# Performance work log

Measured on AMD Instinct MI355X. Metric: run time of the kernel, lower is better.

Reference implementation:

```python
"""One inference step of a hybrid diffusion / flow-matching backbone (4 interleaved layers).

Layer l uses token mixer (l mod 4): 0 = windowed GQA with per-head sink and 2-D axial rotary,
1 = chunked gMLP spatial gating, 2 = short gated convolution, 3 = FNet Fourier mixing.
Every layer is followed by a gated ConvFFN. Pre-RMSNorm + adaLN (shift, scale, gate) on every
sub-layer, plain residual adds, one final RMSNorm. Context tokens form an un-noised prefix
that runs through the same weights, modulated by c_ctx, and only reads context tokens.

Inputs:
  x_prompt (BATCH, SEQ, D_MODEL)          context tokens of group (i)
  x_sample (DEC_BATCH, DEC_SEQ, D_MODEL)  noisy latent tokens of group (ii), grid width GRID_W
  cache_k, cache_v (DEC_BATCH, N_ATTN, PAST_LEN, N_KV_HEADS, HEAD_DIM)  cached context keys/values
  c (DEC_BATCH, D_MODEL)                  conditioning vectors of group (ii)
  c_ctx (D_MODEL,)                        learned context modulation vector
  followed by the weights.
Output tuple:
  (y_prompt (BATCH, SEQ, D_MODEL),
   y_sample (DEC_BATCH, DEC_SEQ, D_MODEL),
   new_cache_k (BATCH, N_ATTN, SEQ, N_KV_HEADS, HEAD_DIM),
   new_cache_v (BATCH, N_ATTN, SEQ, N_KV_HEADS, HEAD_DIM))
"""
import jax, jax.numpy as jnp
from jax import lax

D_MODEL = 1024
BATCH = 32
SEQ = 256
DEPTH = 4
DEC_BATCH = 2
DEC_SEQ = 2048
PAST_LEN = 512

GRID_W = 64
N_MIXERS = 4
N_ATTN = (DEPTH + 3) // 4
N_SGU = (DEPTH + 2) // 4
N_SCONV = (DEPTH + 1) // 4
N_FOURIER = DEPTH // 4
N_HEADS = 16
N_KV_HEADS = 4
HEAD_DIM = 64
Q_PER_KV = N_HEADS // N_KV_HEADS
WINDOW = 128
BLOCK = 128
ROPE_THETA = 10000.0
SGU_CHUNK = 128
SGU_GROUPS = 8
SGU_GROUP_DIM = D_MODEL // SGU_GROUPS
FOURIER_GROUPS = 8
FOURIER_GROUP_DIM = D_MODEL // FOURIER_GROUPS
CONV_W = 3
D_FF = 2816
EPS = 1e-6
NEG_BIG = -1e30


def rms_norm(x, g):
    xf = x.astype(jnp.float32)
    y = xf * lax.rsqrt(jnp.mean(xf * xf, axis=-1, keepdims=True) + EPS)
    return (y * g.astype(jnp.float32)).astype(x.dtype)


def layer_norm(x, g):
    xf = x.astype(jnp.float32)
    mu = jnp.mean(xf, axis=-1, keepdims=True)
    xc = xf - mu
    y = xc * lax.rsqrt(jnp.mean(xc * xc, axis=-1, keepdims=True) + EPS)
    return (y * g.astype(jnp.float32)).astype(x.dtype)


def modulate(x, g, shift, scale):
    return rms_norm(x, g) * (1 + scale) + shift


def conv3_centred(x, w):
    xp = jnp.pad(x, ((0, 0), (1, 1), (0, 0)))
    return xp[:, :-2] * w[0] + xp[:, 1:-1] * w[1] + xp[:, 2:] * w[2]


def _rotate(x, pos):
    half = x.shape[-1] // 2
    inv = ROPE_THETA ** (-jnp.arange(half, dtype=jnp.float32) / half)
    ang = pos.astype(jnp.float32)[:, None] * inv[None, :]
    cos = jnp.cos(ang)[None, :, None, :]
    sin = jnp.sin(ang)[None, :, None, :]
    x1 = x[..., :half].astype(jnp.float32)
    x2 = x[..., half:].astype(jnp.float32)
    return jnp.concatenate([x1 * cos - x2 * sin, x2 * cos + x1 * sin], axis=-1).astype(x.dtype)


def axial_rope(x):
    t = jnp.arange(x.shape[1])
    row, col = t // GRID_W, t % GRID_W
    h = x.shape[-1] // 2
    return jnp.concatenate([_rotate(x[..., :h], row), _rotate(x[..., h:], col)], axis=-1)


def split_qkv(h, wqkv):
    B, T, _ = h.shape
    qkv = h @ wqkv
    nq, nk = N_HEADS * HEAD_DIM, N_KV_HEADS * HEAD_DIM
    q = qkv[..., :nq].reshape(B, T, N_HEADS, HEAD_DIM)
    k = qkv[..., nq:nq + nk].reshape(B, T, N_KV_HEADS, HEAD_DIM)
    v = qkv[..., nq + nk:].reshape(B, T, N_KV_HEADS, HEAD_DIM)
    return q, k, v


def context_attention(q, k, v, sink):
    B, S = q.shape[:2]
    nq = S // BLOCK
    qb = q.reshape(B, nq, BLOCK, N_KV_HEADS, Q_PER_KV, HEAD_DIM).transpose(1, 0, 2, 3, 4, 5)
    sink_l = sink.astype(jnp.float32).reshape(N_KV_HEADS, Q_PER_KV)[None, :, :, None, None]
    scale = HEAD_DIM ** -0.5

    def one_block(qblk):
        s = jnp.einsum('bqkgd,bskd->bkgqs', qblk, k).astype(jnp.float32) * scale
        s = jnp.concatenate([s, jnp.broadcast_to(sink_l, s.shape[:-1] + (1,))], axis=-1)
        p = jax.nn.softmax(s, axis=-1)[..., :-1].astype(v.dtype)
        return jnp.einsum('bkgqs,bskd->bqkgd', p, v)

    o = lax.map(one_block, qb)
    return o.transpose(1, 0, 2, 3, 4, 5).reshape(B, S, N_HEADS * HEAD_DIM)


def latent_attention(q, k, v, ck, cv, sink):
    B, T = q.shape[:2]
    nb = T // BLOCK
    P = ck.shape[1]
    L = 3 * BLOCK
    qb = q.reshape(B, nb, BLOCK, N_KV_HEADS, Q_PER_KV, HEAD_DIM)

    def band(x):
        xp = jnp.pad(x, ((0, 0), (BLOCK, BLOCK), (0, 0), (0, 0)))
        xp = xp.reshape(B, nb + 2, BLOCK, N_KV_HEADS, HEAD_DIM)
        return jnp.concatenate([xp[:, :-2], xp[:, 1:-1], xp[:, 2:]], axis=2)

    kb, vb = band(k), band(v)
    qpos = jnp.arange(nb)[:, None] * BLOCK + jnp.arange(BLOCK)[None, :]
    kpos = jnp.arange(nb)[:, None] * BLOCK - BLOCK + jnp.arange(L)[None, :]
    rel = kpos[:, None, :] - qpos[:, :, None]
    valid = (jnp.abs(rel) <= WINDOW) & (kpos[:, None, :] >= 0) & (kpos[:, None, :] < T)
    scale = HEAD_DIM ** -0.5
    s_loc = jnp.einsum('bnqkgd,bnskd->bnkgqs', qb, kb).astype(jnp.float32) * scale
    s_loc = jnp.where(valid[None, :, None, None], s_loc, NEG_BIG)
    s_ctx = jnp.einsum('bnqkgd,bskd->bnkgqs', qb, ck).astype(jnp.float32) * scale
    sink_l = sink.astype(jnp.float32).reshape(N_KV_HEADS, Q_PER_KV)[None, None, :, :, None, None]
    s = jnp.concatenate([s_loc, s_ctx, jnp.broadcast_to(sink_l, s_loc.shape[:-1] + (1,))], axis=-1)
    p = jax.nn.softmax(s, axis=-1)
    p_loc = p[..., :L].astype(v.dtype)
    p_ctx = p[..., L:L + P].astype(v.dtype)
    o = (jnp.einsum('bnkgqs,bnskd->bnqkgd', p_loc, vb)
         + jnp.einsum('bnkgqs,bskd->bnqkgd', p_ctx, cv))
    return o.reshape(B, T, N_HEADS * HEAD_DIM)


def attn_mixer_context(h, wqkv, wo, sink):
    q, k, v = split_qkv(h, wqkv)
    return context_attention(q, k, v, sink) @ wo, k, v


def attn_mixer_latent(h, ck, cv, wqkv, wo, sink):
    q, k, v = split_qkv(h, wqkv)
    q, k = axial_rope(q), axial_rope(k)
    return latent_attention(q, k, v, ck, cv, sink) @ wo


def sgu_mixer(h, w_in, ln_g, w_s, b_s, w_out):
    B, T, _ = h.shape
    z = jax.nn.gelu(h @ w_in)
    u, v = z[..., :D_MODEL], z[..., D_MODEL:]
    v = layer_norm(v, ln_g)
    n = T // SGU_CHUNK
    vc = v.reshape(B, n, SGU_CHUNK, SGU_GROUPS, SGU_GROUP_DIM)
    mixed = jnp.einsum('gpr,bnrgc->bnpgc', w_s, vc) + b_s.T[None, None, :, :, None]
    return (u * mixed.reshape(B, T, D_MODEL)) @ w_out


def short_conv_mixer(h, w_in, conv_w, w_out):
    p = h @ w_in
    b, cg, xin = p[..., :D_MODEL], p[..., D_MODEL:2 * D_MODEL], p[..., 2 * D_MODEL:]
    y = conv3_centred(cg * xin, conv_w)
    return (b * y) @ w_out


def fourier_mixer(h, w_out):
    B, T, _ = h.shape
    hg = h.astype(jnp.float32).reshape(B, T, FOURIER_GROUPS, FOURIER_GROUP_DIM)
    f = jnp.fft.fft2(hg, axes=(1, 3), norm='ortho').real
    return f.reshape(B, T, D_MODEL).astype(h.dtype) @ w_out


def conv_ffn(h, w_up, conv_w, w_down):
    a = conv3_centred(h @ w_up, conv_w)
    g, u = a[..., :D_FF], a[..., D_FF:]
    return (jax.nn.silu(g) * u) @ w_down


def setup_inputs(seed: int = 0) -> dict:
    key = jax.random.key(seed)
    ks = jax.random.split(key, 32)
    D = D_MODEL
    qkv_out = (N_HEADS + 2 * N_KV_HEADS) * HEAD_DIM

    def nrm(k, shape, scale):
        return jax.random.normal(k, shape, jnp.float32) * scale

    return {
        'x_prompt': nrm(ks[0], (BATCH, SEQ, D), 1.0),
        'x_sample': nrm(ks[1], (DEC_BATCH, DEC_SEQ, D), 1.0),
        'cache_k': nrm(ks[2], (DEC_BATCH, N_ATTN, PAST_LEN, N_KV_HEADS, HEAD_DIM), 1.0),
        'cache_v': nrm(ks[3], (DEC_BATCH, N_ATTN, PAST_LEN, N_KV_HEADS, HEAD_DIM), 1.0),
        'c': nrm(ks[4], (DEC_BATCH, D), 1.0),
        'c_ctx': nrm(ks[5], (D,), 1.0),
        'ada_w': nrm(ks[6], (DEPTH, D, 6 * D), 0.5 * D ** -0.5),
        'ada_b': nrm(ks[7], (DEPTH, 6 * D), 0.02),
        'norm_mix_g': 1.0 + nrm(ks[8], (DEPTH, D), 0.02),
        'norm_ffn_g': 1.0 + nrm(ks[9], (DEPTH, D), 0.02),
        'final_g': 1.0 + nrm(ks[10], (D,), 0.02),
        'attn_wqkv': nrm(ks[11], (N_ATTN, D, qkv_out), D ** -0.5),
        'attn_wo': nrm(ks[12], (N_ATTN, N_HEADS * HEAD_DIM, D), (N_HEADS * HEAD_DIM) ** -0.5),
        'attn_sink': nrm(ks[13], (N_ATTN, N_HEADS), 0.5),
        'sgu_w_in': nrm(ks[14], (N_SGU, D, 2 * D), D ** -0.5),
        'sgu_ln_g': 1.0 + nrm(ks[15], (N_SGU, D), 0.02),
        'sgu_w_s': nrm(ks[16], (N_SGU, SGU_GROUPS, SGU_CHUNK, SGU_CHUNK), SGU_CHUNK ** -0.5),
        'sgu_b_s': 1.0 + nrm(ks[17], (N_SGU, SGU_GROUPS, SGU_CHUNK), 0.02),
        'sgu_w_out': nrm(ks[18], (N_SGU, D, D), D ** -0.5),
        'sc_w_in': nrm(ks[19], (N_SCONV, D, 3 * D), D ** -0.5),
        'sc_conv': nrm(ks[20], (N_SCONV, CONV_W, D), CONV_W ** -0.5),
        'sc_w_out': nrm(ks[21], (N_SCONV, D, D), D ** -0.5),
        'fn_w_out': nrm(ks[22], (N_FOURIER, D, D), D ** -0.5),
        'ffn_w_up': nrm(ks[23], (DEPTH, D, 2 * D_FF), D ** -0.5),
        'ffn_conv': nrm(ks[24], (DEPTH, CONV_W, 2 * D_FF), CONV_W ** -0.5),
        'ffn_w_down': nrm(ks[25], (DEPTH, D_FF, D), D_FF ** -0.5),
    }


def reference(x_prompt, x_sample, cache_k, cache_v, c, c_ctx, ada_w, ada_b, norm_mix_g,
              norm_ffn_g, final_g, attn_wqkv, attn_wo, attn_sink, sgu_w_in, sgu_ln_g, sgu_w_s,
              sgu_b_s, sgu_w_out, sc_w_in, sc_conv, sc_w_out, fn_w_out, ffn_w_up, ffn_conv,
              ffn_w_down):
    xp, xs = x_prompt, x_sample
    new_k, new_v = [], []
    for l in range(DEPTH):
        kind, j = l % N_MIXERS, l // N_MIXERS
        mod_p = (jax.nn.silu(c_ctx) @ ada_w[l] + ada_b[l])[None, None, :]
        mod_s = (jax.nn.silu(c) @ ada_w[l] + ada_b[l])[:, None, :]
        sh1p, sc1p, g1p, sh2p, sc2p, g2p = jnp.split(mod_p, 6, axis=-1)
        sh1s, sc1s, g1s, sh2s, sc2s, g2s = jnp.split(mod_s, 6, axis=-1)
        hp = modulate(xp, norm_mix_g[l], sh1p, sc1p)
        hs = modulate(xs, norm_mix_g[l], sh1s, sc1s)
        if kind == 0:
            dp, kp, vp = attn_mixer_context(hp, attn_wqkv[j], attn_wo[j], attn_sink[j])
            new_k.append(kp)
            new_v.append(vp)
            ds = attn_mixer_latent(hs, cache_k[:, j], cache_v[:, j], attn_wqkv[j], attn_wo[j],
                                   attn_sink[j])
        elif kind == 1:
            dp = sgu_mixer(hp, sgu_w_in[j], sgu_ln_g[j], sgu_w_s[j], sgu_b_s[j], sgu_w_out[j])
            ds = sgu_mixer(hs, sgu_w_in[j], sgu_ln_g[j], sgu_w_s[j], sgu_b_s[j], sgu_w_out[j])
        elif kind == 2:
            dp = short_conv_mixer(hp, sc_w_in[j], sc_conv[j], sc_w_out[j])
            ds = short_conv_mixer(hs, sc_w_in[j], sc_conv[j], sc_w_out[j])
        else:
            dp = fourier_mixer(hp, fn_w_out[j])
            ds = fourier_mixer(hs, fn_w_out[j])
        xp = xp + g1p * dp
        xs = xs + g1s * ds
        hp = modulate(xp, norm_ffn_g[l], sh2p, sc2p)
        hs = modulate(xs, norm_ffn_g[l], sh2s, sc2s)
        xp = xp + g2p * conv_ffn(hp, ffn_w_up[l], ffn_conv[l], ffn_w_down[l])
        xs = xs + g2s * conv_ffn(hs, ffn_w_up[l], ffn_conv[l], ffn_w_down[l])
    y_prompt = rms_norm(xp, final_g)
    y_sample = rms_norm(xs, final_g)
    new_cache_k = jnp.stack(new_k, axis=1)
    new_cache_v = jnp.stack(new_v, axis=1)
    return (y_prompt, y_sample, new_cache_k, new_cache_v)
```

## Files before the change

kernel.hip:

```cpp
#include <hip/hip_runtime.h>
#include <cstdio>

#define LAS __attribute__((address_space(3)))
#define GAS __attribute__((address_space(1)))
typedef unsigned short bf16_t;
typedef short bf16x8 __attribute__((ext_vector_type(8)));
typedef float f32x4 __attribute__((ext_vector_type(4)));
typedef float f32x2 __attribute__((ext_vector_type(2)));
typedef unsigned u32x4 __attribute__((ext_vector_type(4)));
typedef unsigned u32x2 __attribute__((ext_vector_type(2)));

constexpr int D = 1024, MP = 8192, MS = 4096, M = MP + MS, DFF = 2816, TS = 2048, TP = 256;
constexpr float EPS = 1e-6f;
constexpr int NWAVES = 8;
#ifndef MK_PER_PHASE
#define MK_PER_PHASE 0
#endif
#ifndef MK_PH_LO
#define MK_PH_LO 0
#endif
#ifndef MK_PH_HI
#define MK_PH_HI 29
#endif
#ifndef MK_MASK
#define MK_MASK 0xffffffffu
#endif
#define EN(b) (((MK_MASK) >> (b)) & 1u)
#ifndef MK_REP_KIND
#define MK_REP_KIND 4
#endif
#ifndef MK_REP_N
#define MK_REP_N 1
#endif

namespace pg8 {
constexpr int BM = 256, BK = 64, HALF = 128, HTB = HALF * BK * 2, STAGE_BYTES = 8 * HTB, NXCD = 8, WGM = 8;
__host__ __device__ __forceinline__ int lds_byte(int r, int c) { const int st = (r >> 4) * 2 + (c >> 5), rr = r & 15, cc = c & 31, ob = rr * 64 + cc * 2; return st * 1024 + (ob ^ (((ob >> 9) & 1) << 5)); }
__host__ __device__ __forceinline__ void stage_rc(int b, int& R, int& C) { const int st = b / 1024, sb = b % 1024, swz = sb ^ (((sb >> 9) & 1) << 5); R = (st >> 1) * 16 + swz / 64; C = (st & 1) * 32 + (swz % 64) / 2; }
__host__ __device__ __forceinline__ int perm32(int rho) { const int n = rho >> 4, i = rho & 15; return 8 * (i >> 2) + 4 * n + (i & 3); }

struct Unit { int pm, pn, row0; const char* a; const char* b; };
struct Cfg { int lda, ldb, nt; };

__device__ __forceinline__ unsigned cvt_pk_bf16(float lo, float hi) { unsigned r; asm volatile("v_cvt_pk_bf16_f32 %0, %1, %2" : "=v"(r) : "v"(lo), "v"(hi)); return r; }

template <int LDA, int LDB, int NT, class Epi, class Sched>
__device__ __forceinline__ void gemm_phase(LAS unsigned char* lds, const Sched& S, const Epi& E) {
    constexpr Cfg g{LDA, LDB, NT};
    int tid_ = threadIdx.x; asm volatile("" : "+v"(tid_));
    const int tid = tid_, wid = __builtin_amdgcn_readfirstlane(tid >> 6), lane = tid & 63, wr = wid >> 2, wc = wid & 3, fr = lane & 15, fq = lane >> 4;
    const int nt = g.nt;
    unsigned voffA[2], voffB[2];
#pragma unroll
    for (int i = 0; i < 2; ++i) { int R, C; stage_rc(tid * 16 + i * 8192, R, C); const int Rb = Epi::PERM ? ((R & ~31) + perm32(R & 31)) : R;
        voffA[i] = (unsigned)(R * g.lda + C) * 2u; voffB[i] = (unsigned)(Rb * g.ldb + C) * 2u; }
    const size_t kstep = (size_t)(BK * 2);
    const size_t hstepA = (size_t)HALF * g.lda * 2, hstepB = (size_t)HALF * g.ldb * 2;
    const unsigned ldsw = (unsigned)wid * 1024u;
    const int aoff = lds_byte(wr * 64 + fr, fq * 8), boff = lds_byte(wc * 32 + fr, fq * 8);
#define PG8_SA(b, h) (((b) * 2 + (h)) * HTB)
#define PG8_SB(b, h) ((4 + (b) * 2 + (h)) * HTB)
#define PG8_STAGE(bufoff, gbase, voff) do { _Pragma("unroll") for (int _i = 0; _i < 2; ++_i) { unsigned _vo = (voff)[_i]; asm volatile("" : "+v"(_vo)); \
        __builtin_amdgcn_global_load_lds((const unsigned*)((const char*)(gbase) + _vo), (LAS unsigned*)(lds + (bufoff) + ldsw + _i * 8192), 16, 0, 0); } } while (0)
#define PG8_LDA(dst, b, h) do { _Pragma("unroll") for (int m = 0; m < 4; ++m) _Pragma("unroll") for (int k = 0; k < 2; ++k) dst[m][k] = *(const LAS bf16x8*)(lds + PG8_SA(b, h) + aoff + m * 2048 + k * 1024); } while (0)
#define PG8_LDB(dst, b, h) do { _Pragma("unroll") for (int n = 0; n < 2; ++n) _Pragma("unroll") for (int k = 0; k < 2; ++k) dst[n][k] = *(const LAS bf16x8*)(lds + PG8_SB(b, h) + boff + n * 2048 + k * 1024); } while (0)
#define PG8_MMA(ai, bj, At, Bt) do { __builtin_amdgcn_s_setprio(1); _Pragma("unroll") for (int m = 0; m < 4; ++m) _Pragma("unroll") for (int n = 0; n < 2; ++n) _Pragma("unroll") for (int k = 0; k < 2; ++k) \
        acc[ai][bj][m][n] = __builtin_amdgcn_mfma_f32_16x16x32_bf16(Bt[n][k], At[m][k], acc[ai][bj][m][n], 0, 0, 0); __builtin_amdgcn_s_setprio(0); } while (0)
#define PG8_WAIT_V(n) asm volatile("s_waitcnt vmcnt(" #n ")" ::: "memory")
#define PG8_WAIT_L(n) asm volatile("s_waitcnt lgkmcnt(" #n ")" ::: "memory")
#define PG8_BAR __builtin_amdgcn_s_barrier()
#define PG8_SCHED __builtin_amdgcn_sched_barrier(0)
    Unit cur, nxt; int ui = 0;
    if (!S.next(0, cur)) return;
    f32x4 acc[2][2][4][2];
#pragma unroll
    for (int a = 0; a < 2; ++a)
#pragma unroll
        for (int b = 0; b < 2; ++b)
#pragma unroll
            for (int m = 0; m < 4; ++m)
#pragma unroll
                for (int n = 0; n < 2; ++n) acc[a][b][m][n] = (f32x4){0.f, 0.f, 0.f, 0.f};
    bf16x8 At[4][2], B0[2][2], B1[2][2];
    const char* cA = cur.a; const char* cB = cur.b;
    PG8_STAGE(PG8_SB(0, 0), cB, voffB); PG8_STAGE(PG8_SB(0, 1), cB + hstepB, voffB); PG8_STAGE(PG8_SA(0, 0), cA, voffA); PG8_STAGE(PG8_SA(0, 1), cA + hstepA, voffA);
    if (wr == 1) PG8_BAR;
    PG8_WAIT_V(2); PG8_BAR;
    PG8_STAGE(PG8_SB(1, 0), cB + kstep, voffB); PG8_STAGE(PG8_SA(1, 0), cA + kstep, voffA); PG8_STAGE(PG8_SB(1, 1), cB + hstepB + kstep, voffB);
    PG8_WAIT_V(6); PG8_BAR;
    for (;;) {
        const bool has_next = S.next(ui + 1, nxt);
        const char* nA = has_next ? nxt.a : cA; const char* nB = has_next ? nxt.b : cB;
        for (int t = 0; t < nt; t += 2) {
            const bool last = (t == nt - 2);
            const char* a1 = cA + (size_t)(t + 1) * kstep;
            const char* a2 = last ? nA : cA + (size_t)(t + 2) * kstep; const char* b2 = last ? nB : cB + (size_t)(t + 2) * kstep;
            const char* a3 = a2 + kstep; const char* b3 = b2 + kstep;
            PG8_LDB(B0, 0, 0); PG8_LDB(B1, 0, 1); PG8_SCHED; PG8_LDA(At, 0, 0); PG8_STAGE(PG8_SA(1, 1), a1 + hstepA, voffA);
            PG8_WAIT_V(8); PG8_WAIT_L(0); PG8_BAR; PG8_MMA(0, 0, At, B0); PG8_MMA(0, 1, At, B1); PG8_BAR; PG8_SCHED;
            PG8_LDA(At, 0, 1); PG8_STAGE(PG8_SB(0, 0), b2, voffB); PG8_STAGE(PG8_SB(0, 1), b2 + hstepB, voffB); PG8_STAGE(PG8_SA(0, 0), a2, voffA);
            PG8_WAIT_V(8); PG8_WAIT_L(0); PG8_BAR; PG8_MMA(1, 0, At, B0); PG8_MMA(1, 1, At, B1); PG8_BAR; PG8_SCHED;
            PG8_LDB(B0, 1, 0); PG8_LDB(B1, 1, 1); PG8_SCHED; PG8_LDA(At, 1, 0); PG8_STAGE(PG8_SA(0, 1), a2 + hstepA, voffA);
            PG8_WAIT_V(8); PG8_WAIT_L(0); PG8_BAR; PG8_MMA(0, 0, At, B0); PG8_MMA(0, 1, At, B1); PG8_BAR; PG8_SCHED;
            PG8_LDA(At, 1, 1); PG8_STAGE(PG8_SB(1, 0), b3, voffB); PG8_STAGE(PG8_SB(1, 1), b3 + hstepB, voffB); PG8_STAGE(PG8_SA(1, 0), a3, voffA);
            PG8_WAIT_V(8); PG8_WAIT_L(0); PG8_BAR; PG8_MMA(1, 0, At, B0); PG8_MMA(1, 1, At, B1); PG8_BAR; PG8_SCHED;
        }
        if (wr == 0) PG8_BAR;
        E(acc, cur, wr, wc, fr, fq, ui);
        if (!has_next) break;
#pragma unroll
        for (int a = 0; a < 2; ++a)
#pragma unroll
            for (int b = 0; b < 2; ++b)
#pragma unroll
                for (int m = 0; m < 4; ++m)
#pragma unroll
                    for (int n = 0; n < 2; ++n) acc[a][b][m][n] = (f32x4){0.f, 0.f, 0.f, 0.f};
        cur = nxt; cA = nA; cB = nB; ++ui;
        if (wr == 1) PG8_BAR;
    }
    PG8_WAIT_V(0);
    PG8_BAR;
#undef PG8_SA
#undef PG8_SB
#undef PG8_STAGE
#undef PG8_LDA
#undef PG8_LDB
#undef PG8_MMA
#undef PG8_WAIT_V
#undef PG8_WAIT_L
#undef PG8_BAR
#undef PG8_SCHED
}
}
using pg8::Unit; using pg8::cvt_pk_bf16;

constexpr size_t MiB = 1u << 20;
constexpr size_t WS_CTL = 0, CTL_ZERO_BYTES = 64 * 1024;
constexpr size_t WS_MOD = 1 * MiB;
constexpr size_t WS_ROPE = WS_MOD + 512 * 1024;
constexpr size_t WS_STATS = WS_ROPE + 64 * 1024;
constexpr size_t WS_WQKV = 4 * MiB;
constexpr size_t WS_WO = WS_WQKV + 3 * MiB;
constexpr size_t WS_WSGI = WS_WO + 2 * MiB;
constexpr size_t WS_WSGO = WS_WSGI + 4 * MiB;
constexpr size_t WS_WSCI = WS_WSGO + 2 * MiB;
constexpr size_t WS_WSCO = WS_WSCI + 6 * MiB;
constexpr size_t WS_WFNO = WS_WSCO + 2 * MiB;
constexpr size_t WS_WUP = WS_WFNO + 2 * MiB;
constexpr size_t WUP_BYTES = (size_t)2 * DFF * D * 2;
constexpr size_t WS_WDN = WS_WUP + 4 * WUP_BYTES;
constexpr size_t WDN_BYTES = (size_t)D * DFF * 2;
constexpr size_t WS_WS = WS_WDN + 4 * WDN_BYTES;
constexpr size_t WS_A1 = WS_WS + 256 * 1024;
constexpr size_t WS_A2P = WS_A1 + 256 * 1024;
constexpr size_t WS_A2S = WS_A2P + 256 * 1024;
constexpr size_t WS_CK = WS_A2S + 16 * MiB;
constexpr size_t WS_CVT = WS_CK + 512 * 1024;
constexpr size_t WS_X = WS_CVT + 512 * 1024;
constexpr size_t WS_H = WS_X + (size_t)M * D * 4;
constexpr size_t WS_BIG = WS_H + (size_t)(M + 256) * D * 2;
constexpr size_t WS_END = WS_BIG + 72 * MiB;
constexpr size_t WS_ACT = WS_BIG;
constexpr size_t WS_Q = WS_BIG;
constexpr size_t WS_KB = WS_Q + 24 * MiB;
constexpr size_t WS_VT = WS_KB + 6 * MiB;
constexpr size_t WS_U = WS_BIG;
constexpr size_t WS_V = WS_BIG + 24 * MiB;
constexpr size_t WS_YB = WS_BIG;
constexpr size_t WS_YT = WS_BIG;
static_assert(WS_YB + (size_t)256 * 2 * 16 * 512 * 16 <= WS_END, "yb");
static_assert(WS_ACT + (size_t)M * DFF * 2 <= WS_END, "act");
constexpr size_t WS_H2 = WS_END;
constexpr size_t WS_TOTAL = WS_H2 + (size_t)M * D * 2;

constexpr size_t OUT_NK = (size_t)M * D, OUT_NV = OUT_NK + (size_t)MP * 256;

#define XB_TMO      128
#define XB_XCNT(j)  (256  + 64 * (j))
#define XB_XSUB(j)  (1280 + 64 * (j))
#define XB_XGEN(j)  (2304 + 64 * (j))
#define XB_TOP      3328
#define XB_TOPGEN   3392
#define XCD_BAR_WORDS 3456
#define XB_SPIN_CAP (1u << 22)
__device__ __forceinline__ unsigned xb_ld(unsigned* p)              { return __hip_atomic_load(p, __ATOMIC_RELAXED, __HIP_MEMORY_SCOPE_AGENT); }
__device__ __forceinline__ unsigned xb_add(unsigned* p, unsigned v) { return __hip_atomic_fetch_add(p, v, __ATOMIC_RELAXED, __HIP_MEMORY_SCOPE_AGENT); }
__device__ __forceinline__ unsigned xb_xcc_id() { return (unsigned)__builtin_amdgcn_s_getreg((3 << 11) | 20) & 0xFu; }
#define XB_SPIN(cond, bar) do { unsigned _sp = 0; while (cond) { __builtin_amdgcn_s_sleep(1); \
    if ((++_sp & 255u) == 0u) { if (xb_ld(&(bar)[XB_TMO])) break; if (_sp > XB_SPIN_CAP) { atomicAdd(&(bar)[XB_TMO], 1u); break; } } } } while (0)
struct XcdBarrier { unsigned* bar; unsigned x; volatile LAS unsigned* st; };
__device__ __forceinline__ XcdBarrier xcd_barrier_post(unsigned* bar, volatile LAS unsigned* st) {
    XcdBarrier b; b.bar = bar; b.x = xb_xcc_id(); b.st = st;
    if (threadIdx.x == 0) (void)xb_add(&bar[XB_XCNT(b.x)], 1u);
    return b;
}
__device__ __forceinline__ void xcd_barrier_complete(unsigned* bar, unsigned x, unsigned& nloc, unsigned& nx) {
    const unsigned G = gridDim.x * gridDim.y * gridDim.z;
    unsigned sum, cnt, mine, sp = 0u;
    for (;;) {
        sum = 0u; cnt = 0u; mine = 0u;
#pragma unroll
        for (unsigned j = 0; j < 16; ++j) { const unsigned c = xb_ld(&bar[XB_XCNT(j)]); sum += c; cnt += (c > 0u) ? 1u : 0u; mine = (j == x) ? c : mine; }
        if (sum == G) break;
        __builtin_amdgcn_s_sleep(1);
        if ((++sp & 255u) == 0u) { if (xb_ld(&bar[XB_TMO])) break; if (sp > XB_SPIN_CAP) { atomicAdd(&bar[XB_TMO], 1u); break; } }
    }
    nloc = mine > 0u ? mine : 1u; nx = cnt > 0u ? cnt : 1u;
}
__device__ __forceinline__ void xcd_barrier(const XcdBarrier& b) {
    asm volatile("s_waitcnt vmcnt(0)" ::: "memory");
    __syncthreads();
    if (threadIdx.x == 0) {
        unsigned* bar = b.bar;
        __builtin_amdgcn_s_waitcnt(0);
        unsigned nloc = b.st[0], nx = b.st[1];
        if (nloc == 0u) { xcd_barrier_complete(bar, b.x, nloc, nx); b.st[0] = nloc; b.st[1] = nx; }
        const unsigned old = xb_add(&bar[XB_XSUB(b.x)], 1u);
        const unsigned gen = old / nloc;
        if (old + 1u == (gen + 1u) * nloc) {
            __builtin_amdgcn_fence(__ATOMIC_RELEASE, "agent");
            asm volatile("s_waitcnt vmcnt(0)" ::: "memory");
            const unsigned og = xb_add(&bar[XB_TOP], 1u);
            const unsigned tg = og / nx;
            if (og + 1u == (tg + 1u) * nx) xb_add(&bar[XB_TOPGEN], 1u);
            else XB_SPIN(xb_ld(&bar[XB_TOPGEN]) == tg, bar);
            __builtin_amdgcn_fence(__ATOMIC_ACQUIRE, "agent");
            xb_add(&bar[XB_XGEN(b.x)], 1u);
            asm volatile("s_waitcnt vmcnt(0)" ::: "memory");
        } else {
            XB_SPIN(xb_ld(&bar[XB_XGEN(b.x)]) == gen, bar);
            __builtin_amdgcn_fence(__ATOMIC_ACQUIRE, "agent");
            asm volatile("s_waitcnt vmcnt(0)" ::: "memory");
        }
    }
    __syncthreads();
}

#define LDS_WAIT() asm volatile("s_waitcnt lgkmcnt(0)" ::: "memory")
__device__ __forceinline__ unsigned f2bf(float f) { unsigned u = __builtin_bit_cast(unsigned, f); return (u + 0x7fffu + ((u >> 16) & 1u)) >> 16; }
__device__ __forceinline__ unsigned pk2(float lo, float hi) { return f2bf(lo) | (f2bf(hi) << 16); }
__device__ __forceinline__ float bf2f(unsigned short b) { return __builtin_bit_cast(float, (unsigned)b << 16); }
__device__ __forceinline__ float wave_sum(float v) {
#pragma unroll
    for (int o = 1; o < 64; o <<= 1) v += __shfl_xor(v, o);
    return v;
}
__device__ __forceinline__ float rows_max(float x) {
    auto s = __builtin_amdgcn_permlane16_swap(__float_as_uint(x), __float_as_uint(x), false, false); x = fmaxf(__uint_as_float(s[0]), __uint_as_float(s[1]));
    auto t = __builtin_amdgcn_permlane32_swap(__float_as_uint(x), __float_as_uint(x), false, false); return fmaxf(__uint_as_float(t[0]), __uint_as_float(t[1])); }
__device__ __forceinline__ float rows_sum(float x) {
    auto s = __builtin_amdgcn_permlane16_swap(__float_as_uint(x), __float_as_uint(x), false, false); x = __uint_as_float(s[0]) + __uint_as_float(s[1]);
    auto t = __builtin_amdgcn_permlane32_swap(__float_as_uint(x), __float_as_uint(x), false, false); return __uint_as_float(t[0]) + __uint_as_float(t[1]); }
__device__ __forceinline__ float fast_exp2(float x) { return __builtin_amdgcn_exp2f(x); }
__device__ __forceinline__ float fast_rcp(float x) { return __builtin_amdgcn_rcpf(x); }
__device__ __forceinline__ float silu_f(float x) { return x * fast_rcp(1.f + fast_exp2(-1.4426950408889634f * x)); }
__device__ __forceinline__ float gelu_f(float x) { const float u = x * (1.f + 0.044715f * x * x); return x * fast_rcp(1.f + fast_exp2(-2.302208198f * u)); }
__device__ __forceinline__ int conv_row0(int pm) { if (pm < 32) return 256 * pm; const int s = (pm - 32) / 9, i = (pm - 32) % 9; return MP + TS * s + 254 * i - 1; }
template <int CTRL> __device__ __forceinline__ float dpp(float v) { return __builtin_bit_cast(float, __builtin_amdgcn_update_dpp(0, __builtin_bit_cast(int, v), CTRL, 0xf, 0xf, false)); }
template <int CTRL> __device__ __forceinline__ f32x4 dpp4(f32x4 v) { return (f32x4){dpp<CTRL>(v[0]), dpp<CTRL>(v[1]), dpp<CTRL>(v[2]), dpp<CTRL>(v[3])}; }
#define DPP_ROR1 0x121
#define DPP_ROR15 0x12F

template <int NM, int NN, int CONV, int LDA, int LDB>
struct Order {
    int G, c; const char* A; const char* B;
    __device__ __forceinline__ void init(int G_, int c_, const void* A_, const void* B_) { G = G_; c = c_; A = (const char*)A_; B = (const char*)B_; }
    __device__ __forceinline__ bool next(int i, Unit& u) const {
        constexpr int nwg = NM * NN;
        const int L = i * G + c; if (L >= nwg) return false;
        int wgid = L; { constexpr int q = nwg / pg8::NXCD, r = nwg % pg8::NXCD; const int xcd = wgid % pg8::NXCD, off = wgid / pg8::NXCD; wgid = (xcd < r ? xcd * (q + 1) : r * (q + 1) + (xcd - r) * q) + off; }
        constexpr int nig = pg8::WGM * NN; const int gid = wgid / nig, fm = gid * pg8::WGM, gsz = (NM - fm) < pg8::WGM ? (NM - fm) : pg8::WGM;
        u.pm = fm + ((wgid % nig) % gsz); u.pn = (wgid % nig) / gsz;
        u.row0 = CONV ? conv_row0(u.pm) : 256 * u.pm;
        u.a = A + (long)u.row0 * (long)(LDA * 2); u.b = B + (size_t)u.pn * (size_t)(256 * LDB * 2); return true;
    }
};

typedef const GAS float* cfp_t;
struct Frame {
    LAS unsigned char* lds; int tid, lane, wave, G, blk;
    const __attribute__((address_space(4))) cfp_t* in; float* out; unsigned char* ws;
};
__device__ __forceinline__ void frame_refresh(Frame& F) {
    int t = threadIdx.x; asm volatile("" : "+v"(t)); F.tid = t; F.lane = t & 63; F.wave = __builtin_amdgcn_readfirstlane(t >> 6);
}
constexpr int RING_BYTES = 131072, XCH_OFF = RING_BYTES  , MISC_OFF = XCH_OFF + 8192 + 320, LDS_BYTES = 147456;
__device__ __forceinline__ int vec_plain(int pm) { return pm < 32 ? 0 : 1 + (pm - 32) / 8; }
__device__ __forceinline__ int vec_conv(int pm) { return pm < 32 ? 0 : 1 + (pm - 32) / 9; }

struct EpiRes {
    static constexpr bool PERM = false;
    const float* src0; const float* src1; float* X; const float* modl; int gate_idx;
    __device__ __forceinline__ void operator()(const f32x4 (&acc)[2][2][4][2], const Unit& u, int wr, int wc, int fr, int fq, int) const {
        const int col0 = u.pn * 256 + wc * 32 + 4 * fq;
        const float* gate = modl + vec_plain(u.pm) * 6 * D + gate_idx * D;
        const float* src = u.row0 < MP ? src0 + (size_t)u.row0 * D : src1 + (size_t)(u.row0 - MP) * D;
        f32x4 gv[2][2];
#pragma unroll
        for (int bj = 0; bj < 2; ++bj)
#pragma unroll
            for (int n = 0; n < 2; ++n) gv[bj][n] = *(const f32x4*)(gate + col0 + bj * 128 + n * 16);
#pragma unroll
        for (int ai = 0; ai < 2; ++ai)
#pragma unroll
            for (int m = 0; m < 4; ++m) { const int r = ai * 128 + wr * 64 + m * 16 + fr; const float* sp = src + (size_t)r * D + col0; float* xp = X + (size_t)(u.row0 + r) * D + col0;
#pragma unroll
                for (int bj = 0; bj < 2; ++bj)
#pragma unroll
                    for (int n = 0; n < 2; ++n) { const f32x4 s = *(const f32x4*)(sp + bj * 128 + n * 16); *(f32x4*)(xp + bj * 128 + n * 16) = s + gv[bj][n] * acc[ai][bj][m][n]; }
                asm volatile("" ::: "memory"); }
    }
};
struct EpiBf16 {
    static constexpr bool PERM = true;
    bf16_t* O; int ldc;
    __device__ __forceinline__ void operator()(const f32x4 (&acc)[2][2][4][2], const Unit& u, int wr, int wc, int fr, int fq, int) const {
        const int col0 = u.pn * 256 + wc * 32 + 8 * fq;
#pragma unroll
        for (int ai = 0; ai < 2; ++ai)
#pragma unroll
            for (int m = 0; m < 4; ++m) { bf16_t* rowp = O + (size_t)(u.row0 + ai * 128 + wr * 64 + m * 16 + fr) * ldc + col0;
#pragma unroll
                for (int bj = 0; bj < 2; ++bj) { const f32x4 v0 = acc[ai][bj][m][0], v1 = acc[ai][bj][m][1];
                    u32x4 w; w.x = cvt_pk_bf16(v0[0], v0[1]); w.y = cvt_pk_bf16(v0[2], v0[3]); w.z = cvt_pk_bf16(v1[0], v1[1]); w.w = cvt_pk_bf16(v1[2], v1[3]);
                    *(u32x4*)(rowp + bj * 128) = w; } }
    }
};
struct EpiQKV {
    static constexpr bool PERM = false;
    bf16_t* Q; bf16_t* KB; bf16_t* VT; float* outk; float* outv; const float* rope;
    __device__ __forceinline__ void operator()(f32x4 (&acc)[2][2][4][2], const Unit& u, int wr, int wc, int fr, int fq, int) const {
        const bool samp = u.pm >= 32;
        const int c0 = wc * 32 + 4 * fq;
        if (samp && u.pn <= 4) {
            const int half = wc & 1;
#pragma unroll
            for (int ai = 0; ai < 2; ++ai)
#pragma unroll
                for (int m = 0; m < 4; ++m) { const int t = (u.row0 - MP + ai * 128 + wr * 64 + m * 16 + fr) & (TS - 1); const int pos = half ? (t & 63) : (t >> 6);
                    const f32x4 cs = *(const f32x4*)(rope + pos * 16 + 4 * fq), sn = *(const f32x4*)(rope + 1024 + pos * 16 + 4 * fq);
#pragma unroll
                    for (int bj = 0; bj < 2; ++bj) { const f32x4 x1 = acc[ai][bj][m][0], x2 = acc[ai][bj][m][1]; acc[ai][bj][m][0] = x1 * cs - x2 * sn; acc[ai][bj][m][1] = x2 * cs + x1 * sn; } }
        }
        if (u.pn <= 4) {
            bf16_t* base = u.pn < 4 ? Q + u.pn * 256 : KB; const int ldc = u.pn < 4 ? D : 256;
#pragma unroll
            for (int ai = 0; ai < 2; ++ai)
#pragma unroll
                for (int m = 0; m < 4; ++m) { const int row = u.row0 + ai * 128 + wr * 64 + m * 16 + fr; bf16_t* rowp = base + (size_t)row * ldc + c0;
#pragma unroll
                    for (int bj = 0; bj < 2; ++bj)
#pragma unroll
                        for (int n = 0; n < 2; ++n) { const f32x4 v = acc[ai][bj][m][n]; u32x2 w; w.x = cvt_pk_bf16(v[0], v[1]); w.y = cvt_pk_bf16(v[2], v[3]); *(u32x2*)(rowp + bj * 128 + n * 16) = w;
                            if (u.pn == 4 && !samp) *(f32x4*)(outk + (size_t)row * 256 + c0 + bj * 128 + n * 16) = v; } }
        } else {
            const int T = samp ? TS : TP;
            bf16_t* vt = samp ? VT + (size_t)32 * 65536 + (size_t)((u.row0 - MP) / TS) * 256 * TS : VT + (size_t)(u.row0 / TP) * 65536;
#pragma unroll
            for (int ai = 0; ai < 2; ++ai)
#pragma unroll
                for (int m = 0; m < 4; ++m) { const int row = u.row0 + ai * 128 + wr * 64 + m * 16 + fr; const int t = samp ? ((row - MP) & (TS - 1)) : (row & (TP - 1));
                    unsigned vo = (unsigned)(c0 * T + t); asm volatile("" : "+v"(vo));
#pragma unroll
                    for (int bj = 0; bj < 2; ++bj)
#pragma unroll
                        for (int n = 0; n < 2; ++n) { const f32x4 v = acc[ai][bj][m][n]; const int c = c0 + bj * 128 + n * 16;
#pragma unroll
                            for (int j = 0; j < 4; ++j) vt[vo + (unsigned)((bj * 128 + n * 16 + j) * T)] = (bf16_t)f2bf(v[j]);
                            if (!samp) *(f32x4*)(outv + (size_t)row * 256 + c) = v; } }
        }
    }
};
__device__ __forceinline__ f32x4 conv_m(f32x4 cur, f32x4 pe, f32x4 ne, f32x4 w0, f32x4 w1, f32x4 w2, int fr) {
    const f32x4 up = dpp4<DPP_ROR1>(cur), dn = dpp4<DPP_ROR15>(cur);
    const f32x4 prev = fr > 0 ? up : pe, next = fr < 15 ? dn : ne;
    return w0 * prev + w1 * cur + w2 * next;
}
__device__ __forceinline__ void mask_rows(f32x4 (&acc)[2][2][4][2], const Unit& u, int wr, int fr) {
    if (u.pm < 32) return;
    const int i = (u.pm - 32) % 9; if (i != 0 && i != 8) return;
    const int t0 = 254 * i - 1;
#pragma unroll
    for (int ai = 0; ai < 2; ++ai)
#pragma unroll
        for (int m = 0; m < 4; ++m) { const int t = t0 + ai * 128 + wr * 64 + m * 16 + fr; if (t < 0 || t >= TS) {
#pragma unroll
            for (int bj = 0; bj < 2; ++bj)
#pragma unroll
                for (int n = 0; n < 2; ++n) acc[ai][bj][m][n] = (f32x4){0.f, 0.f, 0.f, 0.f}; } }
}
__device__ __forceinline__ bool row_valid(const Unit& u, int r) {
    if (u.pm < 32) return true;
    const int t = 254 * ((u.pm - 32) % 9) - 1 + r; return r >= 1 && r <= 254 && t >= 0 && t < TS;
}
__device__ __forceinline__ void xch_write(LAS float* X, const f32x4 (&acc)[2][2][4][2], int wr, int wc, int fr, int fq) {
#pragma unroll
    for (int ai = 0; ai < 2; ++ai)
#pragma unroll
        for (int bj = 0; bj < 2; ++bj)
#pragma unroll
            for (int n = 0; n < 2; ++n) { const int col = bj * 128 + wc * 32 + 8 * fq + 4 * n;
                if (fr == 0) *(LAS f32x4*)(X + ((2 * ai + wr) * 2 + 0) * 256 + col) = acc[ai][bj][0][n];
                if (fr == 15) *(LAS f32x4*)(X + ((2 * ai + wr) * 2 + 1) * 256 + col) = acc[ai][bj][3][n]; }
}
__device__ __forceinline__ f32x4 xch_top(const LAS float* X, int b, int col) { return b > 0 ? *(const LAS f32x4*)(X + ((b - 1) * 2 + 1) * 256 + col) : (f32x4){0.f, 0.f, 0.f, 0.f}; }
__device__ __forceinline__ f32x4 xch_bot(const LAS float* X, int b, int col) { return b < 3 ? *(const LAS f32x4*)(X + ((b + 1) * 2 + 0) * 256 + col) : (f32x4){0.f, 0.f, 0.f, 0.f}; }

struct EpiUp {
    static constexpr bool PERM = true;
    bf16_t* ACT; const float* cw; LAS float* X;
    __device__ __forceinline__ void operator()(f32x4 (&acc)[2][2][4][2], const Unit& u, int wr, int wc, int fr, int fq, int) const {
        asm volatile("" : "+v"(fr), "+v"(fq));
        mask_rows(acc, u, wr, fr);
        xch_write(X, acc, wr, wc, fr, fq);
        LDS_WAIT(); __builtin_amdgcn_s_barrier(); asm volatile("" ::: "memory");
        const int chl = wc * 32 + 8 * fq;
#pragma unroll
        for (int n = 0; n < 2; ++n) {
            const int ch = u.pn * 128 + chl + 4 * n;
            f32x4 wg[3], wu[3];
#pragma unroll
            for (int k = 0; k < 3; ++k) { wg[k] = *(const f32x4*)(cw + k * 2 * DFF + ch); wu[k] = *(const f32x4*)(cw + k * 2 * DFF + DFF + ch); }
#pragma unroll
            for (int ai = 0; ai < 2; ++ai) {
                const int b = 2 * ai + wr;
                f32x4 pg = xch_top(X, b, chl + 4 * n), pu = xch_top(X, b, 128 + chl + 4 * n);
#pragma unroll
                for (int m = 0; m < 4; ++m) { const int r = ai * 128 + wr * 64 + m * 16 + fr;
                    const f32x4 vg = acc[ai][0][m][n], vu = acc[ai][1][m][n];
                    const f32x4 ng = m < 3 ? dpp4<DPP_ROR15>(acc[ai][0][m < 3 ? m + 1 : 3][n]) : xch_bot(X, b, chl + 4 * n);
                    const f32x4 nu = m < 3 ? dpp4<DPP_ROR15>(acc[ai][1][m < 3 ? m + 1 : 3][n]) : xch_bot(X, b, 128 + chl + 4 * n);
                    const f32x4 og = conv_m(vg, pg, ng, wg[0], wg[1], wg[2], fr), ou = conv_m(vu, pu, nu, wu[0], wu[1], wu[2], fr);
                    pg = dpp4<DPP_ROR1>(vg); pu = dpp4<DPP_ROR1>(vu);
                    f32x4 a;
#pragma unroll
                    for (int j = 0; j < 4; ++j) a[j] = silu_f(og[j]) * ou[j];
                    if (row_valid(u, r)) { u32x2 w; w.x = cvt_pk_bf16(a[0], a[1]); w.y = cvt_pk_bf16(a[2], a[3]); *(u32x2*)(ACT + (size_t)(u.row0 + r) * DFF + ch) = w; } }
            }
        }
    }
};
struct EpiSgu {
    static constexpr bool PERM = true;
    bf16_t* U; bf16_t* V; f32x2* STATS;
    __device__ __forceinline__ void operator()(f32x4 (&acc)[2][2][4][2], const Unit& u, int wr, int wc, int fr, int fq, int) const {
        const bool isv = u.pn >= 4; bf16_t* O = isv ? V : U; const int col0 = (u.pn & 3) * 256 + wc * 32 + 8 * fq;
#pragma unroll
        for (int ai = 0; ai < 2; ++ai)
#pragma unroll
            for (int m = 0; m < 4; ++m) { const int row = u.row0 + ai * 128 + wr * 64 + m * 16 + fr; bf16_t* rowp = O + (size_t)row * D + col0; float s1 = 0.f, s2 = 0.f;
#pragma unroll
                for (int bj = 0; bj < 2; ++bj) { f32x4 v0 = acc[ai][bj][m][0], v1 = acc[ai][bj][m][1];
#pragma unroll
                    for (int j = 0; j < 4; ++j) { v0[j] = gelu_f(v0[j]); v1[j] = gelu_f(v1[j]); s1 += v0[j] + v1[j]; s2 += v0[j] * v0[j] + v1[j] * v1[j]; }
                    u32x4 w; w.x = cvt_pk_bf16(v0[0], v0[1]); w.y = cvt_pk_bf16(v0[2], v0[3]); w.z = cvt_pk_bf16(v1[0], v1[1]); w.w = cvt_pk_bf16(v1[2], v1[3]);
                    *(u32x4*)(rowp + bj * 128) = w; }
                if (isv) { s1 += __shfl_xor(s1, 16); s1 += __shfl_xor(s1, 32); s2 += __shfl_xor(s2, 16); s2 += __shfl_xor(s2, 32);
                    if (fq == 0) STATS[(size_t)row * 16 + (u.pn - 4) * 4 + wc] = (f32x2){s1, s2}; } }
    }
};
struct EpiSc {
    static constexpr bool PERM = true;
    f32x4* YB; bf16_t* BY; const float* cw; LAS float* X;
    __device__ __forceinline__ void operator()(f32x4 (&acc)[2][2][4][2], const Unit& u, int wr, int wc, int fr, int fq, int ui) const {
        asm volatile("" : "+v"(fr), "+v"(fq));
        const int q = u.pn / 3, s = u.pn % 3, chl = wc * 32 + 8 * fq;
        if (s < 2) {
            mask_rows(acc, u, wr, fr);
#pragma unroll
            for (int ai = 0; ai < 2; ++ai)
#pragma unroll
                for (int m = 0; m < 4; ++m)
#pragma unroll
                    for (int n = 0; n < 2; ++n) acc[ai][0][m][n] = acc[ai][0][m][n] * acc[ai][1][m][n];
            xch_write(X, acc, wr, wc, fr, fq);
            LDS_WAIT(); __builtin_amdgcn_s_barrier(); asm volatile("" ::: "memory");
#pragma unroll
            for (int n = 0; n < 2; ++n) {
                const int ch = q * 256 + s * 128 + chl + 4 * n;
                f32x4 w[3];
#pragma unroll
                for (int k = 0; k < 3; ++k) w[k] = *(const f32x4*)(cw + k * D + ch);
#pragma unroll
                for (int ai = 0; ai < 2; ++ai) { const int b = 2 * ai + wr;
                    f32x4 pp = xch_top(X, b, chl + 4 * n);
#pragma unroll
                    for (int m = 0; m < 4; ++m) { const f32x4 v = acc[ai][0][m][n];
                        const f32x4 nn = m < 3 ? dpp4<DPP_ROR15>(acc[ai][0][m < 3 ? m + 1 : 3][n]) : xch_bot(X, b, chl + 4 * n);
                        const f32x4 o = conv_m(v, pp, nn, w[0], w[1], w[2], fr); pp = dpp4<DPP_ROR1>(v);
                        unsigned yo = (unsigned)((s * 16 + (ai * 4 + m) * 2 + n) * 512) + threadIdx.x; asm volatile("" : "+v"(yo)); YB[yo] = o; } }
            }
        } else {
#pragma unroll
            for (int ai = 0; ai < 2; ++ai)
#pragma unroll
                for (int m = 0; m < 4; ++m) { const int r = ai * 128 + wr * 64 + m * 16 + fr; const bool ok = row_valid(u, r);
#pragma unroll
                    for (int bj = 0; bj < 2; ++bj) { unsigned yo = (unsigned)((bj * 16 + (ai * 4 + m) * 2) * 512) + threadIdx.x; asm volatile("" : "+v"(yo)); const f32x4 y0 = YB[yo], y1 = YB[yo + 512];
                        const f32x4 v0 = acc[ai][bj][m][0] * y0, v1 = acc[ai][bj][m][1] * y1;
                        u32x4 w; w.x = cvt_pk_bf16(v0[0], v0[1]); w.y = cvt_pk_bf16(v0[2], v0[3]); w.z = cvt_pk_bf16(v1[0], v1[1]); w.w = cvt_pk_bf16(v1[2], v1[3]);
                        if (ok) *(u32x4*)(BY + (size_t)(u.row0 + r) * D + q * 256 + bj * 128 + chl) = w; }
                    asm volatile("" ::: "memory"); }
        }
    }
};
struct OrderSc {
    int c; const char* A; const char* B;
    __device__ __forceinline__ bool next(int i, Unit& u) const {
        if (c >= 200 || i >= 3) return false;
        u.pm = c >> 2; u.pn = 3 * (c & 3) + i; u.row0 = conv_row0(u.pm); u.a = A + (long)u.row0 * (D * 2); u.b = B + (size_t)u.pn * 256 * D * 2; return true; }
};
struct EpiFn1 {
    static constexpr bool PERM = true;
    bf16_t* YT;
    __device__ __forceinline__ void operator()(const f32x4 (&acc)[2][2][4][2], const Unit& u, int wr, int wc, int fr, int fq, int) const {
        const int part = u.pm & 1, ch0 = (u.pm >> 1) * 256, tok0 = u.pn * 256;
        bf16_t* base; int T, t0;
        if (tok0 < MP) { T = TP; base = YT + (size_t)(tok0 / TP) * D * 2 * TP; t0 = 0; }
        else { T = TS; base = YT + (size_t)32 * D * 2 * TP + (size_t)((tok0 - MP) / TS) * D * 2 * TS; t0 = (tok0 - MP) % TS; }
        const int c0 = wc * 32 + 8 * fq;
#pragma unroll
        for (int ai = 0; ai < 2; ++ai)
#pragma unroll
            for (int m = 0; m < 4; ++m) { bf16_t* rowp = base + (size_t)(ch0 + ai * 128 + wr * 64 + m * 16 + fr) * 2 * T + part * T + t0 + c0;
#pragma unroll
                for (int bj = 0; bj < 2; ++bj) { const f32x4 v0 = acc[ai][bj][m][0], v1 = acc[ai][bj][m][1];
                    u32x4 w; w.x = cvt_pk_bf16(v0[0], v0[1]); w.y = cvt_pk_bf16(v0[2], v0[3]); w.z = cvt_pk_bf16(v1[0], v1[1]); w.w = cvt_pk_bf16(v1[2], v1[3]);
                    *(u32x4*)(rowp + bj * 128) = w; } }
    }
};
struct OrderFn1 {
    int G, c; const char* A1; const char* H;
    __device__ __forceinline__ bool next(int i, Unit& u) const {
        const int L = i * G + c; if (L >= 384) return false;
        u.pm = L & 7; u.pn = L >> 3; u.row0 = 0; u.a = A1 + (size_t)(u.pm & 1) * 256 * 256 * 2; u.b = H + (size_t)u.pn * 256 * D * 2 + (size_t)(u.pm >> 1) * 512; return true; }
};
struct OrderFn2 {
    int c; int samp; const char* A2; const char* YT;
    __device__ __forceinline__ bool next(int i, Unit& u) const {
        if (i > 0) return false;
        if (samp) { if (c >= 64) return false; const int b = c >> 5, tm = (c >> 2) & 7; u.pm = tm; u.pn = c & 3; u.row0 = MP + b * TS + 256 * tm;
            u.a = A2 + (size_t)tm * 256 * 2 * TS * 2; u.b = YT + (size_t)32 * D * 2 * TP * 2 + (size_t)b * D * 2 * TS * 2 + (size_t)u.pn * 256 * 2 * TS * 2; return true; }
        if (c < 64 || c >= 192) return false; const int j = c - 64, s = j >> 2; u.pm = 0; u.pn = j & 3; u.row0 = s * TP;
        u.a = A2; u.b = YT + (size_t)s * D * 2 * TP * 2 + (size_t)u.pn * 256 * 2 * TP * 2; return true; }
};

__device__ __forceinline__ void p0_transpose_item(const float* W, int K, int N, bf16_t* WT, int drow0, LAS float* scr, int kb, int n0, int lane) {
    const int k0 = 64 * kb;
#pragma unroll 8
    for (int i = 0; i < 32; ++i) { const int kk = 2 * i + (lane >> 5); scr[kk * 33 + (lane & 31)] = W[(size_t)(k0 + kk) * N + n0 + (lane & 31)]; }
    LDS_WAIT(); asm volatile("" ::: "memory");
    const int c = lane & 7;
#pragma unroll
    for (int j = 0; j < 4; ++j) { const int n = (lane >> 3) + 8 * j; const LAS float* s = scr + (8 * c) * 33 + n;
        u32x4 o; o.x = pk2(s[0 * 33], s[1 * 33]); o.y = pk2(s[2 * 33], s[3 * 33]); o.z = pk2(s[4 * 33], s[5 * 33]); o.w = pk2(s[6 * 33], s[7 * 33]);
        *(u32x4*)(WT + (size_t)(drow0 + n) * K + k0 + 8 * c) = o; }
    LDS_WAIT(); asm volatile("" ::: "memory");
}
__device__ __forceinline__ int map_plain(int n) { return n; }
__device__ __forceinline__ int map_up(int n) { return n < DFF ? 256 * (n >> 7) + (n & 127) : 256 * ((n - DFF) >> 7) + 128 + ((n - DFF) & 127); }
__device__ __forceinline__ int map_sc(int n) {
    if (n < D) return (3 * (n >> 8) + 2) * 256 + (n & 255);
    const int x = n >= 2 * D, ch = n - D - x * D; return (3 * (ch >> 8) + ((ch >> 7) & 1)) * 256 + x * 128 + (ch & 127);
}
__device__ __forceinline__ void p0_tjob(int& it, int NGW, LAS float* scr, int lane, const float* W, bf16_t* WT, int K, int N, int map) {
    const int nblk = N / 32, nitems = (K / 64) * nblk;
    for (; it < nitems; it += NGW) { const int kb = it / nblk, n0 = (it % nblk) * 32; const int dr = map == 0 ? n0 : (map == 1 ? map_up(n0) : map_sc(n0));
        p0_transpose_item(W, K, N, WT, dr, scr, kb, n0, lane); }
    it -= nitems;
}
__device__ __forceinline__ void p0_prologue(Frame& F) {
    unsigned char* ws = F.ws;
    {
        LAS float* scr = (LAS float*)(F.lds + F.wave * 16384);
        const int gw = F.blk * NWAVES + F.wave, NGW = F.G * NWAVES;
        int it = gw;
        p0_tjob(it, NGW, scr, F.lane, ((const float*)F.in[11]), (bf16_t*)(ws + WS_WQKV), D, 1536, 0);
        p0_tjob(it, NGW, scr, F.lane, ((const float*)F.in[12]), (bf16_t*)(ws + WS_WO), D, D, 0);
        p0_tjob(it, NGW, scr, F.lane, ((const float*)F.in[14]), (bf16_t*)(ws + WS_WSGI), D, 2048, 0);
        p0_tjob(it, NGW, scr, F.lane, ((const float*)F.in[18]), (bf16_t*)(ws + WS_WSGO), D, D, 0);
        p0_tjob(it, NGW, scr, F.lane, ((const float*)F.in[19]), (bf16_t*)(ws + WS_WSCI), D, 3072, 2);
        p0_tjob(it, NGW, scr, F.lane, ((const float*)F.in[21]), (bf16_t*)(ws + WS_WSCO), D, D, 0);
        p0_tjob(it, NGW, scr, F.lane, ((const float*)F.in[22]), (bf16_t*)(ws + WS_WFNO), D, D, 0);
#pragma unroll 1
        for (int l = 0; l < 4; ++l) p0_tjob(it, NGW, scr, F.lane, ((const float*)F.in[23]) + (size_t)l * D * 2 * DFF, (bf16_t*)(ws + WS_WUP + l * WUP_BYTES), D, 2 * DFF, 1);
#pragma unroll 1
        for (int l = 0; l < 4; ++l) p0_tjob(it, NGW, scr, F.lane, ((const float*)F.in[25]) + (size_t)l * DFF * D, (bf16_t*)(ws + WS_WDN + l * WDN_BYTES), DFF, D, 0);
    }
    __syncthreads();
    {
        LAS float* sv = (LAS float*)F.lds;
        LAS float* red = sv + 3 * D;
        for (int i = F.tid; i < D; i += 512) { const float a = ((const float*)F.in[5])[i], b = ((const float*)F.in[4])[i], d = ((const float*)F.in[4])[D + i];
            sv[i] = a / (1.f + expf(-a)); sv[D + i] = b / (1.f + expf(-b)); sv[2 * D + i] = d / (1.f + expf(-d)); }
        __syncthreads();
        float* MODp = (float*)(ws + WS_MOD);
        const int kg = F.tid >> 3, cq = F.tid & 7;
        for (int it = F.blk; it < 768; it += F.G) {
            const int l = it / 192, n0 = (it % 192) * 32;
            const float* w = ((const float*)F.in[6]) + (size_t)l * D * 6 * D + n0 + 4 * cq;
            f32x4 a0 = {0, 0, 0, 0}, a1 = a0, a2 = a0;
#pragma unroll 4
            for (int k = kg; k < D; k += 64) { const f32x4 wv = *(const f32x4*)(w + (size_t)k * 6 * D); a0 += sv[k] * wv; a1 += sv[D + k] * wv; a2 += sv[2 * D + k] * wv; }
            *(LAS f32x4*)(red + (kg * 3 + 0) * 32 + 4 * cq) = a0; *(LAS f32x4*)(red + (kg * 3 + 1) * 32 + 4 * cq) = a1; *(LAS f32x4*)(red + (kg * 3 + 2) * 32 + 4 * cq) = a2;
            __syncthreads();
            if (F.tid < 96) { const int v = F.tid >> 5, cc = F.tid & 31; float s = 0.f;
                for (int g = 0; g < 64; ++g) s += red[(g * 3 + v) * 32 + cc];
                MODp[(l * 3 + v) * 6 * D + n0 + cc] = s + ((const float*)F.in[7])[l * 6 * D + n0 + cc]; }
            __syncthreads();
        }
    }
    {
        const size_t gt = (size_t)F.blk * 512 + F.tid, NGT = (size_t)F.G * 512;
        bf16_t* CK = (bf16_t*)(ws + WS_CK); bf16_t* CVT = (bf16_t*)(ws + WS_CVT); bf16_t* WSb = (bf16_t*)(ws + WS_WS);
        for (size_t i = gt; i < 2 * 512 * 256; i += NGT) { CK[i] = (bf16_t)f2bf(((const float*)F.in[2])[i]);
            const int d = i & 63, kvh = (i >> 6) & 3, j = (i >> 8) & 511, b = i >> 17; CVT[((size_t)(b * 4 + kvh) * 64 + d) * 512 + j] = (bf16_t)f2bf(((const float*)F.in[3])[i]); }
        for (size_t i = gt; i < 8 * 128 * 128; i += NGT) WSb[i] = (bf16_t)f2bf(((const float*)F.in[16])[i]);
        float* rope = (float*)(ws + WS_ROPE);
        for (size_t i = gt; i < 1024; i += NGT) { const int pos = i >> 4, fi = i & 15; const float ang = (float)pos * powf(10000.f, -(float)fi / 16.f); rope[i] = cosf(ang); rope[1024 + i] = sinf(ang); }
        bf16_t* A1 = (bf16_t*)(ws + WS_A1);
        for (size_t i = gt; i < 2 * 256 * 256; i += NGT) { const int part = i >> 16, r = (i >> 8) & 255, k = i & 255; float v = 0.f;
            if ((r >> 7) == (k >> 7)) { const float a = 2.f * (float)(((r & 127) * (k & 127)) & 127) / 128.f; v = (part ? sinpif(a) : cospif(a)) * 0.08838834764831845f; }
            A1[i] = (bf16_t)f2bf(v); }
        bf16_t* A2P = (bf16_t*)(ws + WS_A2P);
        for (size_t i = gt; i < 256 * 512; i += NGT) { const int tp = i >> 9, k = i & 511, t = k & 255; const float a = 2.f * (float)((tp * t) & 255) / 256.f;
            A2P[i] = (bf16_t)f2bf((k < 256 ? cospif(a) : -sinpif(a)) * 0.0625f); }
        bf16_t* A2S = (bf16_t*)(ws + WS_A2S);
        for (size_t i = gt; i < (size_t)2048 * 4096; i += NGT) { const int tp = i >> 12, k = i & 4095, t = k & 2047; const float a = 2.f * (float)((tp * t) & 2047) / 2048.f;
            A2S[i] = (bf16_t)f2bf((k < 2048 ? cospif(a) : -sinpif(a)) * 0.022097086912079608f); }
    }
}

__device__ __forceinline__ void norm_phase(Frame& F, const float* src0, const float* src1, const float* g, const float* modl, int sh_idx, bf16_t* H) {
    const int gw = F.blk * NWAVES + F.wave, NGW = F.G * NWAVES;
    f32x4 gv[4];
#pragma unroll
    for (int j = 0; j < 4; ++j) gv[j] = *(const f32x4*)(g + 256 * j + 4 * F.lane);
    for (int row = gw; row < M; row += NGW) {
        const float* xr = row < MP ? src0 + (size_t)row * D : src1 + (size_t)(row - MP) * D;
        const float* mv = modl + (row < MP ? 0 : 1 + (row - MP) / TS) * 6 * D;
        f32x4 v[4]; float s = 0.f;
#pragma unroll
        for (int j = 0; j < 4; ++j) { v[j] = *(const f32x4*)(xr + 256 * j + 4 * F.lane); s += (v[j][0] * v[j][0] + v[j][1] * v[j][1]) + (v[j][2] * v[j][2] + v[j][3] * v[j][3]); }
        const float r = rsqrtf(wave_sum(s) * (1.f / D) + EPS);
#pragma unroll
        for (int j = 0; j < 4; ++j) { const f32x4 sh = *(const f32x4*)(mv + sh_idx * D + 256 * j + 4 * F.lane), sc = *(const f32x4*)(mv + (sh_idx + 1) * D + 256 * j + 4 * F.lane);
            const f32x4 o = v[j] * r * gv[j] * (1.f + sc) + sh;
            u32x2 w; w.x = pk2(o[0], o[1]); w.y = pk2(o[2], o[3]); *(u32x2*)(H + (size_t)row * D + 256 * j + 4 * F.lane) = w; }
    }
}
__device__ __forceinline__ void final_phase(Frame& F, const float* X, const float* g, float* out) {
    const int gw = F.blk * NWAVES + F.wave, NGW = F.G * NWAVES;
    f32x4 gv[4];
#pragma unroll
    for (int j = 0; j < 4; ++j) gv[j] = *(const f32x4*)(g + 256 * j + 4 * F.lane);
    for (int row = gw; row < M; row += NGW) {
        const float* xr = X + (size_t)row * D; f32x4 v[4]; float s = 0.f;
#pragma unroll
        for (int j = 0; j < 4; ++j) { v[j] = *(const f32x4*)(xr + 256 * j + 4 * F.lane); s += (v[j][0] * v[j][0] + v[j][1] * v[j][1]) + (v[j][2] * v[j][2] + v[j][3] * v[j][3]); }
        const float r = rsqrtf(wave_sum(s) * (1.f / D) + EPS);
#pragma unroll
        for (int j = 0; j < 4; ++j) *(f32x4*)(out + (size_t)row * D + 256 * j + 4 * F.lane) = v[j] * r * gv[j];
    }
}

constexpr int ATT_LDK = 144;
constexpr int ATT_TILE_BYTES = 2 * 64 * ATT_LDK;
struct AttTile { const bf16_t* K; const bf16_t* V; int ldk, ldv, k0, mask; };
__device__ __forceinline__ void att_tile_of(int t, bool lat, int nband, int kband0, const bf16_t* KBs, const bf16_t* VTs, int T, const bf16_t* CKs, const bf16_t* CVTs, AttTile& o) {
    if (t < nband) { const int k0 = kband0 + 64 * t; o.K = KBs + (size_t)k0 * 256; o.V = VTs + k0; o.ldk = 256; o.ldv = T; o.k0 = k0; o.mask = lat; }
    else { const int k0 = 64 * (t - nband); o.K = CKs + (size_t)k0 * 256; o.V = CVTs + k0; o.ldk = 256; o.ldv = 512; o.k0 = k0; o.mask = 0; }
}
__device__ __forceinline__ void attn_phase(Frame& F, const bf16_t* Q, const bf16_t* KB, const bf16_t* VT, const bf16_t* CK, const bf16_t* CVT, const float* sink, bf16_t* O) {
    const int fr = F.lane & 15, g4 = F.lane >> 4, tid = F.tid;
    const int lrow = tid >> 3, lchunk = tid & 7;
    LAS unsigned char* lds = F.lds;
    for (int it = F.blk; it < 768; it += F.G) {
        const bool lat = it < 256; int kvh, chunk, T, rowbase, b = 0; const bf16_t* vt;
        if (lat) { b = it >> 7; kvh = (it >> 5) & 3; chunk = it & 31; T = TS; rowbase = MP + b * TS; vt = VT + (size_t)32 * 65536 + (size_t)b * 256 * TS; }
        else { const int j = it - 256, s = j >> 4; kvh = (j >> 2) & 3; chunk = j & 3; T = TP; rowbase = s * TP; vt = VT + (size_t)s * 65536; }
        const int h = kvh * 4 + (F.wave & 3), q0 = chunk * 64 + (F.wave >> 2) * 32;
        int kband0 = 0, nband = T / 64;
        if (lat) { int lo = 64 * chunk - 128, hi = 64 * chunk + 192; lo = lo < 0 ? 0 : lo; hi = hi > T ? T : hi; kband0 = lo; nband = (hi - lo) / 64; }
        const int ntile = nband + (lat ? 8 : 0);
        const bf16_t* KBs = KB + (size_t)rowbase * 256 + kvh * 64; const bf16_t* VTs = vt + (size_t)(kvh * 64) * T;
        const bf16_t* CKs = CK + (size_t)b * 512 * 256 + kvh * 64; const bf16_t* CVTs = CVT + (size_t)((b * 4 + kvh) * 64) * 512;
        bf16x8 Qf[2][2];
#pragma unroll
        for (int qg = 0; qg < 2; ++qg)
#pragma unroll
            for (int ds = 0; ds < 2; ++ds) Qf[qg][ds] = *(const bf16x8*)(Q + (size_t)(rowbase + q0 + 16 * qg + fr) * D + h * 64 + 32 * ds + 8 * g4);
        float mrun[2], lrun[2]; f32x4 Oa[2][4];
#pragma unroll
        for (int qg = 0; qg < 2; ++qg) { mrun[qg] = sink[h] * 1.4426950408889634f; lrun[qg] = 1.f;
#pragma unroll
            for (int db = 0; db < 4; ++db) Oa[qg][db] = (f32x4){0.f, 0.f, 0.f, 0.f}; }
        AttTile tl; att_tile_of(0, lat, nband, kband0, KBs, VTs, T, CKs, CVTs, tl);
        u32x4 rk = *(const u32x4*)(tl.K + (size_t)lrow * tl.ldk + lchunk * 8), rv = *(const u32x4*)(tl.V + (size_t)lrow * tl.ldv + lchunk * 8);
        __syncthreads();
        *(LAS u32x4*)(lds + lrow * ATT_LDK + lchunk * 16) = rk; *(LAS u32x4*)(lds + 64 * ATT_LDK + lrow * ATT_LDK + lchunk * 16) = rv;
        __syncthreads();
#pragma unroll 1
        for (int t = 0; t < ntile; ++t) {
            const int cur_k0 = tl.k0, cur_mask = tl.mask;
            if (t + 1 < ntile) { att_tile_of(t + 1, lat, nband, kband0, KBs, VTs, T, CKs, CVTs, tl);
                rk = *(const u32x4*)(tl.K + (size_t)lrow * tl.ldk + lchunk * 8); rv = *(const u32x4*)(tl.V + (size_t)lrow * tl.ldv + lchunk * 8); }
            const LAS unsigned char* kb_ = lds + (t & 1) * ATT_TILE_BYTES; const LAS unsigned char* vb_ = kb_ + 64 * ATT_LDK;
#pragma unroll
            for (int sub = 0; sub < 2; ++sub) {
                bf16x8 Kf[2][2], Vf[4];
#pragma unroll
                for (int kb = 0; kb < 2; ++kb)
#pragma unroll
                    for (int ds = 0; ds < 2; ++ds) Kf[kb][ds] = *(const LAS bf16x8*)(kb_ + (32 * sub + 16 * kb + fr) * ATT_LDK + 64 * ds + 16 * g4);
#pragma unroll
                for (int db = 0; db < 4; ++db) { const LAS unsigned char* vp = vb_ + (16 * db + fr) * ATT_LDK + 64 * sub + 8 * g4; const u32x2 lo = *(const LAS u32x2*)vp, hi = *(const LAS u32x2*)(vp + 32);
                    Vf[db] = __builtin_bit_cast(bf16x8, (u32x4){lo.x, lo.y, hi.x, hi.y}); }
                const float c = 0.125f * 1.4426950408889634f;
#pragma unroll
                for (int qg = 0; qg < 2; ++qg) {
                    f32x4 S[2];
#pragma unroll
                    for (int kb = 0; kb < 2; ++kb) { S[kb] = __builtin_amdgcn_mfma_f32_16x16x32_bf16(Kf[kb][0], Qf[qg][0], (f32x4){0.f, 0.f, 0.f, 0.f}, 0, 0, 0); S[kb] = __builtin_amdgcn_mfma_f32_16x16x32_bf16(Kf[kb][1], Qf[qg][1], S[kb], 0, 0, 0); }
                    float mx = -1e30f; const int qpos = q0 + 16 * qg + fr;
#pragma unroll
                    for (int kb = 0; kb < 2; ++kb)
#pragma unroll
                        for (int r = 0; r < 4; ++r) { float x = S[kb][r] * c; if (cur_mask) { const int d = cur_k0 + 32 * sub + 16 * kb + 4 * g4 + r - qpos; if (d > 128 || d < -128) x = -1e30f; } S[kb][r] = x; mx = fmaxf(mx, x); }
                    mx = rows_max(mx);
                    const float mnew = fmaxf(mrun[qg], mx), alpha = fast_exp2(mrun[qg] - mnew);
                    float rs = 0.f;
#pragma unroll
                    for (int kb = 0; kb < 2; ++kb)
#pragma unroll
                        for (int r = 0; r < 4; ++r) { const float p = fast_exp2(S[kb][r] - mnew); S[kb][r] = p; rs += p; }
                    rs = rows_sum(rs);
                    lrun[qg] = lrun[qg] * alpha + rs; mrun[qg] = mnew;
                    u32x4 pw; pw.x = cvt_pk_bf16(S[0][0], S[0][1]); pw.y = cvt_pk_bf16(S[0][2], S[0][3]); pw.z = cvt_pk_bf16(S[1][0], S[1][1]); pw.w = cvt_pk_bf16(S[1][2], S[1][3]);
                    const bf16x8 Pf = __builtin_bit_cast(bf16x8, pw);
#pragma unroll
                    for (int db = 0; db < 4; ++db) { Oa[qg][db] = Oa[qg][db] * alpha; Oa[qg][db] = __builtin_amdgcn_mfma_f32_16x16x32_bf16(Vf[db], Pf, Oa[qg][db], 0, 0, 0); }
                }
            }
            if (t + 1 < ntile) { LAS unsigned char* nb = lds + ((t + 1) & 1) * ATT_TILE_BYTES;
                *(LAS u32x4*)(nb + lrow * ATT_LDK + lchunk * 16) = rk; *(LAS u32x4*)(nb + 64 * ATT_LDK + lrow * ATT_LDK + lchunk * 16) = rv; }
            __syncthreads();
        }
#pragma unroll
        for (int qg = 0; qg < 2; ++qg) { const float inv = 1.f / lrun[qg];
#pragma unroll
            for (int db = 0; db < 4; ++db) { const f32x4 o = Oa[qg][db] * inv; u32x2 w; w.x = cvt_pk_bf16(o[0], o[1]); w.y = cvt_pk_bf16(o[2], o[3]);
                *(u32x2*)(O + (size_t)(rowbase + q0 + 16 * qg + fr) * D + h * 64 + 16 * db + 4 * g4) = w; } }
    }
}

__device__ __forceinline__ void sgu_phase(Frame& F, const bf16_t* U, const bf16_t* V, const f32x2* STATS, const float* ln_g, const bf16_t* WSb, const float* b_s, bf16_t* UM) {
    constexpr int LDT = 136;
    LAS bf16_t* LT = (LAS bf16_t*)F.lds;
    LAS f32x2* ST = (LAS f32x2*)(F.lds + 128 * LDT * 2);
    const int fr = F.lane & 15, g4 = F.lane >> 4;
    for (int it = F.blk; it < 768; it += F.G) {
        const int ch = it >> 3, g = it & 7, r0 = ch * 128;
        if (F.tid < 128) { const f32x2* sp = STATS + (size_t)(r0 + F.tid) * 16; float s1 = 0.f, s2 = 0.f;
#pragma unroll
            for (int k = 0; k < 16; ++k) { const f32x2 p = sp[k]; s1 += p.x; s2 += p.y; }
            const float mu = s1 * (1.f / D), var = s2 * (1.f / D) - mu * mu; ST[F.tid] = (f32x2){mu, rsqrtf(fmaxf(var, 0.f) + EPS)}; }
        __syncthreads();
#pragma unroll
        for (int i = 0; i < 4; ++i) { const int q = F.tid + 512 * i, r = q & 127, c8 = (q >> 7) * 8;
            const u32x4 raw = *(const u32x4*)(V + (size_t)(r0 + r) * D + g * 128 + c8); const f32x2 st = ST[r];
            const f32x4 ga = *(const f32x4*)(ln_g + g * 128 + c8), gb = *(const f32x4*)(ln_g + g * 128 + c8 + 4);
            const unsigned rw[4] = {raw.x, raw.y, raw.z, raw.w};
#pragma unroll
            for (int e = 0; e < 8; ++e) { const float x = bf2f((unsigned short)(e & 1 ? rw[e >> 1] >> 16 : rw[e >> 1] & 0xffff)); const float gg = e < 4 ? ga[e & 3] : gb[e & 3];
                LT[(c8 + e) * LDT + r] = (bf16_t)f2bf((x - st.x) * st.y * gg); } }
        __syncthreads();
        f32x4 acc[8];
#pragma unroll
        for (int cb = 0; cb < 8; ++cb) acc[cb] = (f32x4){0.f, 0.f, 0.f, 0.f};
        const int p = 16 * F.wave + fr;
#pragma unroll
        for (int ks = 0; ks < 4; ++ks) { const bf16x8 bw = *(const bf16x8*)(WSb + (size_t)(g * 128 + p) * 128 + 32 * ks + 8 * g4);
#pragma unroll
            for (int cb = 0; cb < 8; ++cb) { const bf16x8 av = *(const LAS bf16x8*)(LT + (16 * cb + fr) * LDT + 32 * ks + 8 * g4); acc[cb] = __builtin_amdgcn_mfma_f32_16x16x32_bf16(av, bw, acc[cb], 0, 0, 0); } }
        const float bsv = b_s[g * 128 + p];
#pragma unroll
        for (int cb = 0; cb < 8; ++cb) { const size_t off = (size_t)(r0 + p) * D + g * 128 + 16 * cb + 4 * g4; const u32x2 uw = *(const u32x2*)(U + off);
            const float u0 = bf2f((unsigned short)(uw.x & 0xffff)), u1 = bf2f((unsigned short)(uw.x >> 16)), u2 = bf2f((unsigned short)(uw.y & 0xffff)), u3 = bf2f((unsigned short)(uw.y >> 16));
            u32x2 w; w.x = cvt_pk_bf16(u0 * (acc[cb][0] + bsv), u1 * (acc[cb][1] + bsv)); w.y = cvt_pk_bf16(u2 * (acc[cb][2] + bsv), u3 * (acc[cb][3] + bsv)); *(u32x2*)(UM + off) = w; }
        __syncthreads();
    }
}

struct Args { const float* in[26]; float* out; unsigned char* ws; int ph_lo, ph_hi; };
__global__ void __launch_bounds__(NWAVES * 64, 2) mk_fwd(const Args args) {
    extern __shared__ __attribute__((aligned(16))) unsigned char lds_raw[];
    Frame F;
    F.lds = (LAS unsigned char*)lds_raw;
    F.tid = threadIdx.x; F.lane = F.tid & 63; F.wave = __builtin_amdgcn_readfirstlane(F.tid >> 6);
    F.G = gridDim.x; F.blk = blockIdx.x;
    F.in = (const __attribute__((address_space(4))) cfp_t*)__builtin_amdgcn_kernarg_segment_ptr();
    F.out = args.out; F.ws = args.ws;
    unsigned char* ws = args.ws;
    volatile LAS unsigned* MISC = (volatile LAS unsigned*)(F.lds + MISC_OFF);
    if (F.tid < 32) MISC[F.tid] = 0u;
    __syncthreads();
    const int lo = args.ph_lo, hi = args.ph_hi;
    XcdBarrier bar; bar.bar = (unsigned*)(ws + WS_CTL); bar.x = 0; bar.st = nullptr;
    if (hi - lo > 1) bar = xcd_barrier_post((unsigned*)(ws + WS_CTL), MISC + 8);
    LAS float* XCH = (LAS float*)(F.lds + XCH_OFF);
#define CASE_BEGIN() frame_refresh(F); unsigned long long ws_ = (unsigned long long)args.ws, in_ = (unsigned long long)__builtin_amdgcn_kernarg_segment_ptr(); asm volatile("" : "+s"(ws_), "+s"(in_)); \
        unsigned char* ws = (unsigned char*)(GAS unsigned char*)ws_; F.ws = ws; F.in = (const __attribute__((address_space(4))) cfp_t*)in_; \
        float* X = (float*)(ws + WS_X); bf16_t* H = (bf16_t*)(ws + WS_H); bf16_t* H2 = (bf16_t*)(ws + WS_H2); \
        const float* modl = (const float*)(ws + WS_MOD) + l * 3 * 6 * D; const float* xs0 = l == 0 ? ((const float*)F.in[0]) : X; const float* xs1 = l == 0 ? ((const float*)F.in[1]) : X + (size_t)MP * D; \
        (void)X; (void)H; (void)H2; (void)modl; (void)xs0; (void)xs1
#pragma unroll 1
    for (int ph = lo; ph < hi; ++ph) {
        int l = 0, kind;
        if (ph == 0) kind = 0; else if (ph == 28) kind = 12;
        else { l = ph < 8 ? 0 : ph < 15 ? 1 : ph < 21 ? 2 : 3; const int j = ph - (l == 0 ? 1 : l == 1 ? 8 : l == 2 ? 15 : 21), n = l == 2 ? 1 : 2;
            kind = j == 0 ? 1 : j <= n ? (l == 0 ? 1 + j : l == 1 ? 3 + j : l == 2 ? 6 : 6 + j) : j == n + 1 ? 9 : j == n + 2 ? 13 : j == n + 3 ? 10 : 11; }
        const int reps = (kind == MK_REP_KIND || (MK_REP_KIND == 1 && kind == 13)) ? 1 + MK_REP_N : 1;
#pragma unroll 1
        for (int rep = 0; rep < reps; ++rep) {
        if (rep > 0) xcd_barrier(bar);
        switch (kind) {
        case 0: if (EN(0)) { CASE_BEGIN(); p0_prologue(F); } break;
        case 1: if (EN(1)) { CASE_BEGIN(); norm_phase(F, xs0, xs1, ((const float*)F.in[8]) + l * D, modl, 0, H); } break;
        case 13: if (EN(1)) { CASE_BEGIN(); norm_phase(F, X, X + (size_t)MP * D, ((const float*)F.in[9]) + l * D, modl, 3, H); } break;
        case 2: if (EN(2)) { CASE_BEGIN(); Order<48, 6, 0, D, D> S; S.init(F.G, F.blk, H, ws + WS_WQKV);
                EpiQKV E{(bf16_t*)(ws + WS_Q), (bf16_t*)(ws + WS_KB), (bf16_t*)(ws + WS_VT), F.out + OUT_NK, F.out + OUT_NV, (const float*)(ws + WS_ROPE)};
                pg8::gemm_phase<D, D, D / 64>(F.lds, S, E); } break;
        case 3: if (EN(3)) { CASE_BEGIN(); attn_phase(F, (const bf16_t*)(ws + WS_Q), (const bf16_t*)(ws + WS_KB), (const bf16_t*)(ws + WS_VT), (const bf16_t*)(ws + WS_CK), (const bf16_t*)(ws + WS_CVT), ((const float*)F.in[13]), H); } break;
        case 4: if (EN(4)) { CASE_BEGIN(); Order<48, 8, 0, D, D> S; S.init(F.G, F.blk, H, ws + WS_WSGI);
                EpiSgu E{(bf16_t*)(ws + WS_U), (bf16_t*)(ws + WS_V), (f32x2*)(ws + WS_STATS)};
                pg8::gemm_phase<D, D, D / 64>(F.lds, S, E); } break;
        case 5: if (EN(5)) { CASE_BEGIN(); sgu_phase(F, (const bf16_t*)(ws + WS_U), (const bf16_t*)(ws + WS_V), (const f32x2*)(ws + WS_STATS), ((const float*)F.in[15]), (const bf16_t*)(ws + WS_WS), ((const float*)F.in[17]), H); } break;
        case 6: if (EN(6)) { CASE_BEGIN(); OrderSc S{F.blk, (const char*)H, (const char*)(ws + WS_WSCI)};
                EpiSc E{(f32x4*)(ws + WS_YB) + (size_t)F.blk * 2 * 16 * 512, H2, ((const float*)F.in[20]), XCH};
                pg8::gemm_phase<D, D, D / 64>(F.lds, S, E); } break;
        case 7: if (EN(7)) { CASE_BEGIN(); OrderFn1 S{F.G, F.blk, (const char*)(ws + WS_A1), (const char*)H};
                EpiFn1 E{(bf16_t*)(ws + WS_YT)};
                pg8::gemm_phase<256, D, 4>(F.lds, S, E); } break;
        case 8: if (EN(8)) { CASE_BEGIN(); EpiBf16 E{H, D};
                if (F.blk < 64) { OrderFn2 S{F.blk, 1, (const char*)(ws + WS_A2S), (const char*)(ws + WS_YT)}; pg8::gemm_phase<2 * TS, 2 * TS, 2 * TS / 64>(F.lds, S, E); }
                else { OrderFn2 S{F.blk, 0, (const char*)(ws + WS_A2P), (const char*)(ws + WS_YT)}; pg8::gemm_phase<2 * TP, 2 * TP, 2 * TP / 64>(F.lds, S, E); } } break;
        case 9: if (EN(9)) { CASE_BEGIN(); const bf16_t* mix_in = l == 2 ? H2 : H;
                const bf16_t* wout = (const bf16_t*)(ws + (l == 0 ? WS_WO : l == 1 ? WS_WSGO : l == 2 ? WS_WSCO : WS_WFNO));
                Order<48, 4, 0, D, D> S; S.init(F.G, F.blk, mix_in, wout);
                EpiRes E{xs0, xs1, rep == 0 ? X : (float*)(ws + WS_TOTAL), modl, 2};
                pg8::gemm_phase<D, D, D / 64>(F.lds, S, E); } break;
        case 10: if (EN(11)) { CASE_BEGIN(); Order<50, 22, 1, D, D> S; S.init(F.G, F.blk, H, ws + WS_WUP + l * WUP_BYTES);
                EpiUp E{(bf16_t*)(ws + WS_ACT), ((const float*)F.in[24]) + (size_t)l * 3 * 2 * DFF, XCH};
                pg8::gemm_phase<D, D, D / 64>(F.lds, S, E); } break;
        case 11: if (EN(12)) { CASE_BEGIN(); Order<48, 4, 0, DFF, DFF> S; S.init(F.G, F.blk, ws + WS_ACT, ws + WS_WDN + l * WDN_BYTES);
                EpiRes E{X, X + (size_t)MP * D, rep == 0 ? X : (float*)(ws + WS_TOTAL), modl, 5};
                pg8::gemm_phase<DFF, DFF, DFF / 64>(F.lds, S, E); } break;
        default: if (EN(13)) { CASE_BEGIN(); final_phase(F, X, ((const float*)F.in[10]), F.out); } break;
        }
        }
        if (ph + 1 < hi) xcd_barrier(bar);
    }
}

extern "C" void kernel_launch(void* const* d_in, const int* in_sizes, int n_in, void* d_out, int out_size, void* d_ws, size_t ws_size, hipStream_t stream) {
    static int grid = 0;
    if (grid == 0) {
        if (n_in != 26 || ws_size < WS_TOTAL + (MK_REP_N ? (size_t)M * D * 4 : 0)) { fprintf(stderr, "kernel_launch: unexpected n_in %d / ws %zu (need %zu)\n", n_in, ws_size, (size_t)WS_TOTAL); grid = -1; return; }
        int dev = 0, cus = 0;
        if (hipGetDevice(&dev) != hipSuccess || hipDeviceGetAttribute(&cus, hipDeviceAttributeMultiprocessorCount, dev) != hipSuccess) { grid = -1; return; }
        if (hipFuncSetAttribute((const void*)mk_fwd, hipFuncAttributeMaxDynamicSharedMemorySize, LDS_BYTES) != hipSuccess) { fprintf(stderr, "kernel_launch: hipFuncSetAttribute failed\n"); grid = -1; return; }
        (void)hipGetLastError();
        grid = cus;
    }
    if (grid < 0) return;
    (void)hipMemsetAsync((char*)d_ws + WS_CTL, 0, CTL_ZERO_BYTES, stream);
    Args a{};
    for (int i = 0; i < 26; ++i) a.in[i] = (const float*)d_in[i];
    a.out = (float*)d_out; a.ws = (unsigned char*)d_ws;
#if MK_PER_PHASE
    for (int p = MK_PH_LO; p < MK_PH_HI; ++p) { a.ph_lo = p; a.ph_hi = p + 1; hipLaunchKernelGGL(mk_fwd, dim3(grid), dim3(NWAVES * 64), LDS_BYTES, stream, a); }
#else
    a.ph_lo = MK_PH_LO; a.ph_hi = MK_PH_HI;
    hipLaunchKernelGGL(mk_fwd, dim3(grid), dim3(NWAVES * 64), LDS_BYTES, stream, a);
#endif
}
```

Before: 1.916 ms.

## Fuse residual-add with next RMSNorm/adaLN into GEMM epilogue via cross-tile row sums

Result: faster. 1.794 ms (-6.3%).

```diff
diff --git a/kernel.hip b/kernel.hip
--- a/kernel.hip
+++ b/kernel.hip
@@ -20,17 +20,17 @@
 #define MK_PH_LO 0
 #endif
 #ifndef MK_PH_HI
-#define MK_PH_HI 29
+#define MK_PH_HI 21
 #endif
 #ifndef MK_MASK
 #define MK_MASK 0xffffffffu
 #endif
 #define EN(b) (((MK_MASK) >> (b)) & 1u)
 #ifndef MK_REP_KIND
-#define MK_REP_KIND 4
+#define MK_REP_KIND -1
 #endif
 #ifndef MK_REP_N
-#define MK_REP_N 1
+#define MK_REP_N 0
 #endif
 
 namespace pg8 {
@@ -42,13 +42,14 @@
 struct Unit { int pm, pn, row0; const char* a; const char* b; };
 struct Cfg { int lda, ldb, nt; };
 
+__device__ __forceinline__ int lane_id() { return (int)__builtin_amdgcn_mbcnt_hi(~0u, __builtin_amdgcn_mbcnt_lo(~0u, 0u)); }
 __device__ __forceinline__ unsigned cvt_pk_bf16(float lo, float hi) { unsigned r; asm volatile("v_cvt_pk_bf16_f32 %0, %1, %2" : "=v"(r) : "v"(lo), "v"(hi)); return r; }
 
 template <int LDA, int LDB, int NT, class Epi, class Sched>
-__device__ __forceinline__ void gemm_phase(LAS unsigned char* lds, const Sched& S, const Epi& E) {
+__device__ __forceinline__ void gemm_phase(LAS unsigned char* lds, const Sched& S, const Epi& E, int wid) {
     constexpr Cfg g{LDA, LDB, NT};
-    int tid_ = threadIdx.x; asm volatile("" : "+v"(tid_));
-    const int tid = tid_, wid = __builtin_amdgcn_readfirstlane(tid >> 6), lane = tid & 63, wr = wid >> 2, wc = wid & 3, fr = lane & 15, fq = lane >> 4;
+    int lane_ = lane_id(); asm volatile("" : "+v"(lane_));
+    const int lane = lane_, tid = wid * 64 + lane, wr = wid >> 2, wc = wid & 3, fr = lane & 15, fq = lane >> 4;
     const int nt = g.nt;
     unsigned voffA[2], voffB[2];
 #pragma unroll
@@ -106,7 +107,7 @@
             PG8_WAIT_V(8); PG8_WAIT_L(0); PG8_BAR; PG8_MMA(1, 0, At, B0); PG8_MMA(1, 1, At, B1); PG8_BAR; PG8_SCHED;
         }
         if (wr == 0) PG8_BAR;
-        E(acc, cur, wr, wc, fr, fq, ui);
+        E(acc, cur, wid, ui);
         if (!has_next) break;
 #pragma unroll
         for (int a = 0; a < 2; ++a)
@@ -136,7 +137,7 @@
 using pg8::Unit; using pg8::cvt_pk_bf16;
 
 constexpr size_t MiB = 1u << 20;
-constexpr size_t WS_CTL = 0, CTL_ZERO_BYTES = 64 * 1024;
+constexpr size_t WS_CTL = 0, CTL_ZERO_BYTES = 128 * 1024;
 constexpr size_t WS_MOD = 1 * MiB;
 constexpr size_t WS_ROPE = WS_MOD + 512 * 1024;
 constexpr size_t WS_STATS = WS_ROPE + 64 * 1024;
@@ -172,7 +173,11 @@
 static_assert(WS_YB + (size_t)256 * 2 * 16 * 512 * 16 <= WS_END, "yb");
 static_assert(WS_ACT + (size_t)M * DFF * 2 <= WS_END, "act");
 constexpr size_t WS_H2 = WS_END;
-constexpr size_t WS_TOTAL = WS_H2 + (size_t)M * D * 2;
+constexpr size_t WS_HN = WS_H2 + (size_t)M * D * 2;
+constexpr size_t WS_XS = WS_HN + (size_t)(M + 256) * D * 2;
+constexpr size_t WS_TOTAL = WS_XS + (size_t)16 * M * 4 * 4;
+constexpr size_t CTL_CNT = 16384;
+constexpr size_t CTL_TMO = CTL_CNT + 16 * 48 * 64;
 
 constexpr size_t OUT_NK = (size_t)M * D, OUT_NV = OUT_NK + (size_t)MP * 256;
 
@@ -190,9 +195,9 @@
 #define XB_SPIN(cond, bar) do { unsigned _sp = 0; while (cond) { __builtin_amdgcn_s_sleep(1); \
     if ((++_sp & 255u) == 0u) { if (xb_ld(&(bar)[XB_TMO])) break; if (_sp > XB_SPIN_CAP) { atomicAdd(&(bar)[XB_TMO], 1u); break; } } } } while (0)
 struct XcdBarrier { unsigned* bar; unsigned x; volatile LAS unsigned* st; };
-__device__ __forceinline__ XcdBarrier xcd_barrier_post(unsigned* bar, volatile LAS unsigned* st) {
+__device__ __forceinline__ XcdBarrier xcd_barrier_post(unsigned* bar, volatile LAS unsigned* st, bool leader) {
     XcdBarrier b; b.bar = bar; b.x = xb_xcc_id(); b.st = st;
-    if (threadIdx.x == 0) (void)xb_add(&bar[XB_XCNT(b.x)], 1u);
+    if (leader) (void)xb_add(&bar[XB_XCNT(b.x)], 1u);
     return b;
 }
 __device__ __forceinline__ void xcd_barrier_complete(unsigned* bar, unsigned x, unsigned& nloc, unsigned& nx) {
@@ -208,10 +213,10 @@
     }
     nloc = mine > 0u ? mine : 1u; nx = cnt > 0u ? cnt : 1u;
 }
-__device__ __forceinline__ void xcd_barrier(const XcdBarrier& b) {
+__device__ __forceinline__ void xcd_barrier(const XcdBarrier& b, bool leader) {
     asm volatile("s_waitcnt vmcnt(0)" ::: "memory");
     __syncthreads();
-    if (threadIdx.x == 0) {
+    if (leader) {
         unsigned* bar = b.bar;
         __builtin_amdgcn_s_waitcnt(0);
         unsigned nloc = b.st[0], nx = b.st[1];
@@ -241,17 +246,20 @@
 __device__ __forceinline__ unsigned f2bf(float f) { unsigned u = __builtin_bit_cast(unsigned, f); return (u + 0x7fffu + ((u >> 16) & 1u)) >> 16; }
 __device__ __forceinline__ unsigned pk2(float lo, float hi) { return f2bf(lo) | (f2bf(hi) << 16); }
 __device__ __forceinline__ float bf2f(unsigned short b) { return __builtin_bit_cast(float, (unsigned)b << 16); }
-__device__ __forceinline__ float wave_sum(float v) {
-#pragma unroll
-    for (int o = 1; o < 64; o <<= 1) v += __shfl_xor(v, o);
-    return v;
-}
 __device__ __forceinline__ float rows_max(float x) {
     auto s = __builtin_amdgcn_permlane16_swap(__float_as_uint(x), __float_as_uint(x), false, false); x = fmaxf(__uint_as_float(s[0]), __uint_as_float(s[1]));
     auto t = __builtin_amdgcn_permlane32_swap(__float_as_uint(x), __float_as_uint(x), false, false); return fmaxf(__uint_as_float(t[0]), __uint_as_float(t[1])); }
 __device__ __forceinline__ float rows_sum(float x) {
     auto s = __builtin_amdgcn_permlane16_swap(__float_as_uint(x), __float_as_uint(x), false, false); x = __uint_as_float(s[0]) + __uint_as_float(s[1]);
     auto t = __builtin_amdgcn_permlane32_swap(__float_as_uint(x), __float_as_uint(x), false, false); return __uint_as_float(t[0]) + __uint_as_float(t[1]); }
+template <int CTRL> __device__ __forceinline__ float dppx(float v) { return __builtin_bit_cast(float, __builtin_amdgcn_update_dpp(0, __builtin_bit_cast(int, v), CTRL, 0xf, 0xf, false)); }
+__device__ __forceinline__ float wave_sum(float v) {
+    v += dppx<0xB1>(v);
+    v += dppx<0x4E>(v);
+    v += dppx<0x141>(v);
+    v += dppx<0x140>(v);
+    return rows_sum(v);
+}
 __device__ __forceinline__ float fast_exp2(float x) { return __builtin_amdgcn_exp2f(x); }
 __device__ __forceinline__ float fast_rcp(float x) { return __builtin_amdgcn_rcpf(x); }
 __device__ __forceinline__ float silu_f(float x) { return x * fast_rcp(1.f + fast_exp2(-1.4426950408889634f * x)); }
@@ -283,39 +291,102 @@
     const __attribute__((address_space(4))) cfp_t* in; float* out; unsigned char* ws;
 };
 __device__ __forceinline__ void frame_refresh(Frame& F) {
-    int t = threadIdx.x; asm volatile("" : "+v"(t)); F.tid = t; F.lane = t & 63; F.wave = __builtin_amdgcn_readfirstlane(t >> 6);
+    int ln = pg8::lane_id(); asm volatile("" : "+v"(ln)); F.lane = ln; F.tid = F.wave * 64 + ln;
 }
 constexpr int RING_BYTES = 131072, XCH_OFF = RING_BYTES  , MISC_OFF = XCH_OFF + 8192 + 320, LDS_BYTES = 147456;
 __device__ __forceinline__ int vec_plain(int pm) { return pm < 32 ? 0 : 1 + (pm - 32) / 8; }
 __device__ __forceinline__ int vec_conv(int pm) { return pm < 32 ? 0 : 1 + (pm - 32) / 9; }
 
-struct EpiRes {
+struct EpiBase {
+    unsigned char* ws_; int l, aux;
+    __device__ __forceinline__ unsigned char* wsp() const { unsigned long long w = (unsigned long long)ws_; asm volatile("" : "+s"(w)); return (unsigned char*)(GAS unsigned char*)w; }
+    __device__ __forceinline__ static const __attribute__((address_space(4))) cfp_t* kargs() { unsigned long long kp = (unsigned long long)__builtin_amdgcn_kernarg_segment_ptr(); asm volatile("" : "+s"(kp)); return (const __attribute__((address_space(4))) cfp_t*)kp; }
+    __device__ __forceinline__ static const float* inp(const __attribute__((address_space(4))) cfp_t* ka, int k) { return (const float*)ka[k]; }
+    __device__ __forceinline__ static float* outp(const __attribute__((address_space(4))) cfp_t* ka) { return (float*)(GAS float*)ka[26]; }
+    __device__ __forceinline__ static LAS float* xch() { extern __shared__ __attribute__((aligned(16))) unsigned char lds_base_[]; return (LAS float*)((LAS unsigned char*)lds_base_ + XCH_OFF); }
+};
+template <bool FINAL>
+struct EpiResNorm : EpiBase {
     static constexpr bool PERM = false;
-    const float* src0; const float* src1; float* X; const float* modl; int gate_idx;
-    __device__ __forceinline__ void operator()(const f32x4 (&acc)[2][2][4][2], const Unit& u, int wr, int wc, int fr, int fq, int) const {
-        const int col0 = u.pn * 256 + wc * 32 + 4 * fq;
-        const float* gate = modl + vec_plain(u.pm) * 6 * D + gate_idx * D;
+    __device__ __forceinline__ void operator()(f32x4 (&acc)[2][2][4][2], const Unit& u, int wid, int ) const {
+        int lane_ = pg8::lane_id(); asm volatile("" : "+v"(lane_));
+        const int lane = lane_, wr = wid >> 2, wc = wid & 3, fr = lane & 15, fq = lane >> 4; (void)wr; (void)wc; (void)fr; (void)fq;
+        unsigned char* ws = wsp(); const auto ka = kargs();
+        const int isdn = aux & 1, rep = (aux >> 1) & 1, inst = 2 * l + isdn + 8 * rep;
+        float* Xr = (float*)(ws + WS_X); float* X = rep ? (float*)(ws + WS_TOTAL) : Xr;
+        const float* src0 = (!isdn && l == 0) ? inp(ka, 0) : Xr; const float* src1 = (!isdn && l == 0) ? inp(ka, 1) : Xr + (size_t)MP * D;
+        const float* modl = (const float*)(ws + WS_MOD) + l * 3 * 6 * D; const int gate_idx = isdn ? 5 : 2;
+        const float* gn = FINAL ? inp(ka, 10) : (isdn ? inp(ka, 8) + (l + 1) * D : inp(ka, 9) + l * D);
+        const float* modn = isdn ? modl + 3 * 6 * D : modl; const int sh_idx = isdn ? 0 : 3;
+        bf16_t* HN = (bf16_t*)(ws + WS_HN); float* Y = outp(ka);
+        float* xs = (float*)(ws + WS_XS) + (size_t)inst * M * 4; unsigned* cnt = (unsigned*)(ws + WS_CTL + CTL_CNT) + inst * 48 * 16; unsigned* tmo = (unsigned*)(ws + WS_CTL + CTL_TMO);
+        LAS float* L = xch();
+        const int col0 = u.pn * 256 + wc * 32 + 4 * fq, vec = vec_plain(u.pm), tid = wid * 64 + lane;
+        const float* gate = modl + vec * 6 * D + gate_idx * D;
         const float* src = u.row0 < MP ? src0 + (size_t)u.row0 * D : src1 + (size_t)(u.row0 - MP) * D;
-        f32x4 gv[2][2];
-#pragma unroll
-        for (int bj = 0; bj < 2; ++bj)
-#pragma unroll
-            for (int n = 0; n < 2; ++n) gv[bj][n] = *(const f32x4*)(gate + col0 + bj * 128 + n * 16);
-#pragma unroll
-        for (int ai = 0; ai < 2; ++ai)
-#pragma unroll
-            for (int m = 0; m < 4; ++m) { const int r = ai * 128 + wr * 64 + m * 16 + fr; const float* sp = src + (size_t)r * D + col0; float* xp = X + (size_t)(u.row0 + r) * D + col0;
-#pragma unroll
-                for (int bj = 0; bj < 2; ++bj)
-#pragma unroll
-                    for (int n = 0; n < 2; ++n) { const f32x4 s = *(const f32x4*)(sp + bj * 128 + n * 16); *(f32x4*)(xp + bj * 128 + n * 16) = s + gv[bj][n] * acc[ai][bj][m][n]; }
-                asm volatile("" ::: "memory"); }
-    }
-};
-struct EpiBf16 {
+        LAS float* P = L;
+        LAS float* S = L + 1024;
+        {
+            f32x4 gv[2][2];
+#pragma unroll
+            for (int bj = 0; bj < 2; ++bj)
+#pragma unroll
+                for (int n = 0; n < 2; ++n) gv[bj][n] = *(const f32x4*)(gate + col0 + bj * 128 + n * 16);
+#pragma unroll
+            for (int ai = 0; ai < 2; ++ai)
+#pragma unroll
+                for (int m = 0; m < 4; ++m) { const int r = ai * 128 + wr * 64 + m * 16 + fr; const float* sp = src + (size_t)r * D + col0; float* xp = X + (size_t)(u.row0 + r) * D + col0; float ss = 0.f;
+#pragma unroll
+                    for (int bj = 0; bj < 2; ++bj)
+#pragma unroll
+                        for (int n = 0; n < 2; ++n) { const f32x4 sv = *(const f32x4*)(sp + bj * 128 + n * 16); const f32x4 x1 = sv + gv[bj][n] * acc[ai][bj][m][n]; acc[ai][bj][m][n] = x1;
+                            if (!FINAL) *(f32x4*)(xp + bj * 128 + n * 16) = x1; ss += (x1[0] * x1[0] + x1[1] * x1[1]) + (x1[2] * x1[2] + x1[3] * x1[3]); }
+                    ss = rows_sum(ss);
+                    if (fq == 0) P[r * 4 + wc] = ss;
+                    asm volatile("" ::: "memory"); }
+        }
+        LDS_WAIT(); __builtin_amdgcn_s_barrier(); asm volatile("" ::: "memory");
+        if (tid < 256) { const f32x4 p = *(const LAS f32x4*)(P + tid * 4); const float tot = (p[0] + p[1]) + (p[2] + p[3]);
+            __hip_atomic_store(xs + (size_t)(u.row0 + tid) * 4 + u.pn, tot, __ATOMIC_RELAXED, __HIP_MEMORY_SCOPE_AGENT); }
+        asm volatile("s_waitcnt vmcnt(0)" ::: "memory");
+        if (tid < 256 && (tid & 63) == 0) __hip_atomic_fetch_add(cnt + 16 * u.pm, 1u, __ATOMIC_RELAXED, __HIP_MEMORY_SCOPE_AGENT);
+        if (tid < 64) { unsigned sp_ = 0;
+            while ((unsigned)__builtin_amdgcn_readfirstlane(__hip_atomic_load(cnt + 16 * u.pm, __ATOMIC_RELAXED, __HIP_MEMORY_SCOPE_AGENT)) < 16u) {
+                __builtin_amdgcn_s_sleep(1);
+                if ((++sp_ & 1023u) == 0u) { if (__hip_atomic_load(tmo, __ATOMIC_RELAXED, __HIP_MEMORY_SCOPE_AGENT)) break; if (sp_ > (1u << 22)) { __hip_atomic_store(tmo, 1u, __ATOMIC_RELAXED, __HIP_MEMORY_SCOPE_AGENT); break; } } }
+        }
+        asm volatile("s_waitcnt vmcnt(0) lgkmcnt(0)" ::: "memory"); __builtin_amdgcn_s_barrier(); asm volatile("" ::: "memory");
+        if (tid < 256) { const float* sl = xs + (size_t)(u.row0 + tid) * 4; float t = 0.f;
+#pragma unroll
+            for (int k = 0; k < 4; ++k) t += __hip_atomic_load(sl + k, __ATOMIC_RELAXED, __HIP_MEMORY_SCOPE_AGENT);
+            S[tid] = rsqrtf(t * (1.f / D) + EPS); }
+        LDS_WAIT(); __builtin_amdgcn_s_barrier(); asm volatile("" ::: "memory");
+        {
+            f32x4 gm[2][2], sh[2][2];
+#pragma unroll
+            for (int bj = 0; bj < 2; ++bj)
+#pragma unroll
+                for (int n = 0; n < 2; ++n) { const int c = col0 + bj * 128 + n * 16; gm[bj][n] = *(const f32x4*)(gn + c);
+                    if (!FINAL) { const float* mv = modn + vec * 6 * D; gm[bj][n] = gm[bj][n] * (1.f + *(const f32x4*)(mv + (sh_idx + 1) * D + c)); sh[bj][n] = *(const f32x4*)(mv + sh_idx * D + c); } }
+#pragma unroll
+            for (int ai = 0; ai < 2; ++ai)
+#pragma unroll
+                for (int m = 0; m < 4; ++m) { const int r = ai * 128 + wr * 64 + m * 16 + fr; const float rs = S[r];
+#pragma unroll
+                    for (int bj = 0; bj < 2; ++bj)
+#pragma unroll
+                        for (int n = 0; n < 2; ++n) { const int c = col0 + bj * 128 + n * 16;
+                            if (FINAL) { *(f32x4*)(Y + (size_t)(u.row0 + r) * D + c) = acc[ai][bj][m][n] * rs * gm[bj][n]; }
+                            else { const f32x4 h = acc[ai][bj][m][n] * rs * gm[bj][n] + sh[bj][n]; u32x2 w; w.x = cvt_pk_bf16(h[0], h[1]); w.y = cvt_pk_bf16(h[2], h[3]); *(u32x2*)(HN + (size_t)(u.row0 + r) * D + c) = w; } } }
+        }
+    }
+};
+struct EpiBf16 : EpiBase {
     static constexpr bool PERM = true;
-    bf16_t* O; int ldc;
-    __device__ __forceinline__ void operator()(const f32x4 (&acc)[2][2][4][2], const Unit& u, int wr, int wc, int fr, int fq, int) const {
+    __device__ __forceinline__ void operator()(const f32x4 (&acc)[2][2][4][2], const Unit& u, int wid, int ) const {
+        int lane_ = pg8::lane_id(); asm volatile("" : "+v"(lane_));
+        const int lane = lane_, wr = wid >> 2, wc = wid & 3, fr = lane & 15, fq = lane >> 4; (void)wr; (void)wc; (void)fr; (void)fq;
+        bf16_t* O = (bf16_t*)(wsp() + WS_H); constexpr int ldc = D;
         const int col0 = u.pn * 256 + wc * 32 + 8 * fq;
 #pragma unroll
         for (int ai = 0; ai < 2; ++ai)
@@ -327,10 +398,13 @@
                     *(u32x4*)(rowp + bj * 128) = w; } }
     }
 };
-struct EpiQKV {
+struct EpiQKV : EpiBase {
     static constexpr bool PERM = false;
-    bf16_t* Q; bf16_t* KB; bf16_t* VT; float* outk; float* outv; const float* rope;
-    __device__ __forceinline__ void operator()(f32x4 (&acc)[2][2][4][2], const Unit& u, int wr, int wc, int fr, int fq, int) const {
+    __device__ __forceinline__ void operator()(f32x4 (&acc)[2][2][4][2], const Unit& u, int wid, int ) const {
+        int lane_ = pg8::lane_id(); asm volatile("" : "+v"(lane_));
+        const int lane = lane_, wr = wid >> 2, wc = wid & 3, fr = lane & 15, fq = lane >> 4; (void)wr; (void)wc; (void)fr; (void)fq;
+        unsigned char* ws = wsp(); bf16_t* Q = (bf16_t*)(ws + WS_Q); bf16_t* KB = (bf16_t*)(ws + WS_KB); bf16_t* VT = (bf16_t*)(ws + WS_VT); const float* rope = (const float*)(ws + WS_ROPE);
+        float* outk = outp(kargs()) + OUT_NK; float* outv = outk + (OUT_NV - OUT_NK);
         const bool samp = u.pm >= 32;
         const int c0 = wc * 32 + 4 * fq;
         if (samp && u.pn <= 4) {
@@ -407,11 +481,12 @@
 __device__ __forceinline__ f32x4 xch_top(const LAS float* X, int b, int col) { return b > 0 ? *(const LAS f32x4*)(X + ((b - 1) * 2 + 1) * 256 + col) : (f32x4){0.f, 0.f, 0.f, 0.f}; }
 __device__ __forceinline__ f32x4 xch_bot(const LAS float* X, int b, int col) { return b < 3 ? *(const LAS f32x4*)(X + ((b + 1) * 2 + 0) * 256 + col) : (f32x4){0.f, 0.f, 0.f, 0.f}; }
 
-struct EpiUp {
+struct EpiUp : EpiBase {
     static constexpr bool PERM = true;
-    bf16_t* ACT; const float* cw; LAS float* X;
-    __device__ __forceinline__ void operator()(f32x4 (&acc)[2][2][4][2], const Unit& u, int wr, int wc, int fr, int fq, int) const {
-        asm volatile("" : "+v"(fr), "+v"(fq));
+    __device__ __forceinline__ void operator()(f32x4 (&acc)[2][2][4][2], const Unit& u, int wid, int ) const {
+        int lane_ = pg8::lane_id(); asm volatile("" : "+v"(lane_));
+        const int lane = lane_, wr = wid >> 2, wc = wid & 3, fr = lane & 15, fq = lane >> 4; (void)wr; (void)wc; (void)fr; (void)fq;
+        bf16_t* ACT = (bf16_t*)(wsp() + WS_ACT); const float* cw = inp(kargs(), 24) + (size_t)l * 3 * 2 * DFF; LAS float* X = xch();
         mask_rows(acc, u, wr, fr);
         xch_write(X, acc, wr, wc, fr, fq);
         LDS_WAIT(); __builtin_amdgcn_s_barrier(); asm volatile("" ::: "memory");
@@ -441,10 +516,12 @@
         }
     }
 };
-struct EpiSgu {
+struct EpiSgu : EpiBase {
     static constexpr bool PERM = true;
-    bf16_t* U; bf16_t* V; f32x2* STATS;
-    __device__ __forceinline__ void operator()(f32x4 (&acc)[2][2][4][2], const Unit& u, int wr, int wc, int fr, int fq, int) const {
+    __device__ __forceinline__ void operator()(f32x4 (&acc)[2][2][4][2], const Unit& u, int wid, int ) const {
+        int lane_ = pg8::lane_id(); asm volatile("" : "+v"(lane_));
+        const int lane = lane_, wr = wid >> 2, wc = wid & 3, fr = lane & 15, fq = lane >> 4; (void)wr; (void)wc; (void)fr; (void)fq;
+        unsigned char* ws = wsp(); bf16_t* U = (bf16_t*)(ws + WS_U); bf16_t* V = (bf16_t*)(ws + WS_V); f32x2* STATS = (f32x2*)(ws + WS_STATS);
         const bool isv = u.pn >= 4; bf16_t* O = isv ? V : U; const int col0 = (u.pn & 3) * 256 + wc * 32 + 8 * fq;
 #pragma unroll
         for (int ai = 0; ai < 2; ++ai)
@@ -456,15 +533,16 @@
                     for (int j = 0; j < 4; ++j) { v0[j] = gelu_f(v0[j]); v1[j] = gelu_f(v1[j]); s1 += v0[j] + v1[j]; s2 += v0[j] * v0[j] + v1[j] * v1[j]; }
                     u32x4 w; w.x = cvt_pk_bf16(v0[0], v0[1]); w.y = cvt_pk_bf16(v0[2], v0[3]); w.z = cvt_pk_bf16(v1[0], v1[1]); w.w = cvt_pk_bf16(v1[2], v1[3]);
                     *(u32x4*)(rowp + bj * 128) = w; }
-                if (isv) { s1 += __shfl_xor(s1, 16); s1 += __shfl_xor(s1, 32); s2 += __shfl_xor(s2, 16); s2 += __shfl_xor(s2, 32);
+                if (isv) { s1 = rows_sum(s1); s2 = rows_sum(s2);
                     if (fq == 0) STATS[(size_t)row * 16 + (u.pn - 4) * 4 + wc] = (f32x2){s1, s2}; } }
     }
 };
-struct EpiSc {
+struct EpiSc : EpiBase {
     static constexpr bool PERM = true;
-    f32x4* YB; bf16_t* BY; const float* cw; LAS float* X;
-    __device__ __forceinline__ void operator()(f32x4 (&acc)[2][2][4][2], const Unit& u, int wr, int wc, int fr, int fq, int ui) const {
-        asm volatile("" : "+v"(fr), "+v"(fq));
+    __device__ __forceinline__ void operator()(f32x4 (&acc)[2][2][4][2], const Unit& u, int wid, int ui) const {
+        int lane_ = pg8::lane_id(); asm volatile("" : "+v"(lane_));
+        const int lane = lane_, wr = wid >> 2, wc = wid & 3, fr = lane & 15, fq = lane >> 4; (void)wr; (void)wc; (void)fr; (void)fq;
+        unsigned char* ws = wsp(); f32x4* YB = (f32x4*)(ws + WS_YB) + (size_t)aux * 2 * 16 * 512; bf16_t* BY = (bf16_t*)(ws + WS_H2); const float* cw = inp(kargs(), 20); LAS float* X = xch();
         const int q = u.pn / 3, s = u.pn % 3, chl = wc * 32 + 8 * fq;
         if (s < 2) {
             mask_rows(acc, u, wr, fr);
@@ -489,7 +567,7 @@
                     for (int m = 0; m < 4; ++m) { const f32x4 v = acc[ai][0][m][n];
                         const f32x4 nn = m < 3 ? dpp4<DPP_ROR15>(acc[ai][0][m < 3 ? m + 1 : 3][n]) : xch_bot(X, b, chl + 4 * n);
                         const f32x4 o = conv_m(v, pp, nn, w[0], w[1], w[2], fr); pp = dpp4<DPP_ROR1>(v);
-                        unsigned yo = (unsigned)((s * 16 + (ai * 4 + m) * 2 + n) * 512) + threadIdx.x; asm volatile("" : "+v"(yo)); YB[yo] = o; } }
+                        unsigned yo = (unsigned)((s * 16 + (ai * 4 + m) * 2 + n) * 512) + (unsigned)(wid * 64 + lane); asm volatile("" : "+v"(yo)); YB[yo] = o; } }
             }
         } else {
 #pragma unroll
@@ -497,7 +575,7 @@
 #pragma unroll
                 for (int m = 0; m < 4; ++m) { const int r = ai * 128 + wr * 64 + m * 16 + fr; const bool ok = row_valid(u, r);
 #pragma unroll
-                    for (int bj = 0; bj < 2; ++bj) { unsigned yo = (unsigned)((bj * 16 + (ai * 4 + m) * 2) * 512) + threadIdx.x; asm volatile("" : "+v"(yo)); const f32x4 y0 = YB[yo], y1 = YB[yo + 512];
+                    for (int bj = 0; bj < 2; ++bj) { unsigned yo = (unsigned)((bj * 16 + (ai * 4 + m) * 2) * 512) + (unsigned)(wid * 64 + lane); asm volatile("" : "+v"(yo)); const f32x4 y0 = YB[yo], y1 = YB[yo + 512];
                         const f32x4 v0 = acc[ai][bj][m][0] * y0, v1 = acc[ai][bj][m][1] * y1;
                         u32x4 w; w.x = cvt_pk_bf16(v0[0], v0[1]); w.y = cvt_pk_bf16(v0[2], v0[3]); w.z = cvt_pk_bf16(v1[0], v1[1]); w.w = cvt_pk_bf16(v1[2], v1[3]);
                         if (ok) *(u32x4*)(BY + (size_t)(u.row0 + r) * D + q * 256 + bj * 128 + chl) = w; }
@@ -511,10 +589,12 @@
         if (c >= 200 || i >= 3) return false;
         u.pm = c >> 2; u.pn = 3 * (c & 3) + i; u.row0 = conv_row0(u.pm); u.a = A + (long)u.row0 * (D * 2); u.b = B + (size_t)u.pn * 256 * D * 2; return true; }
 };
-struct EpiFn1 {
+struct EpiFn1 : EpiBase {
     static constexpr bool PERM = true;
-    bf16_t* YT;
-    __device__ __forceinline__ void operator()(const f32x4 (&acc)[2][2][4][2], const Unit& u, int wr, int wc, int fr, int fq, int) const {
+    __device__ __forceinline__ void operator()(const f32x4 (&acc)[2][2][4][2], const Unit& u, int wid, int ) const {
+        int lane_ = pg8::lane_id(); asm volatile("" : "+v"(lane_));
+        const int lane = lane_, wr = wid >> 2, wc = wid & 3, fr = lane & 15, fq = lane >> 4; (void)wr; (void)wc; (void)fr; (void)fq;
+        bf16_t* YT = (bf16_t*)(wsp() + WS_YT);
         const int part = u.pm & 1, ch0 = (u.pm >> 1) * 256, tok0 = u.pn * 256;
         bf16_t* base; int T, t0;
         if (tok0 < MP) { T = TP; base = YT + (size_t)(tok0 / TP) * D * 2 * TP; t0 = 0; }
@@ -798,8 +878,9 @@
     extern __shared__ __attribute__((aligned(16))) unsigned char lds_raw[];
     Frame F;
     F.lds = (LAS unsigned char*)lds_raw;
-    F.tid = threadIdx.x; F.lane = F.tid & 63; F.wave = __builtin_amdgcn_readfirstlane(F.tid >> 6);
-    F.G = gridDim.x; F.blk = blockIdx.x;
+    const int wave0 = __builtin_amdgcn_readfirstlane((int)threadIdx.x >> 6);
+    F.wave = wave0; F.lane = pg8::lane_id(); F.tid = wave0 * 64 + F.lane;
+    const int grid0 = gridDim.x, blk0 = blockIdx.x; F.G = grid0; F.blk = blk0;
     F.in = (const __attribute__((address_space(4))) cfp_t*)__builtin_amdgcn_kernarg_segment_ptr();
     F.out = args.out; F.ws = args.ws;
     unsigned char* ws = args.ws;
@@ -808,59 +889,57 @@
     __syncthreads();
     const int lo = args.ph_lo, hi = args.ph_hi;
     XcdBarrier bar; bar.bar = (unsigned*)(ws + WS_CTL); bar.x = 0; bar.st = nullptr;
-    if (hi - lo > 1) bar = xcd_barrier_post((unsigned*)(ws + WS_CTL), MISC + 8);
+    if (hi - lo > 1) bar = xcd_barrier_post((unsigned*)(ws + WS_CTL), MISC + 8, F.tid == 0);
     LAS float* XCH = (LAS float*)(F.lds + XCH_OFF);
-#define CASE_BEGIN() frame_refresh(F); unsigned long long ws_ = (unsigned long long)args.ws, in_ = (unsigned long long)__builtin_amdgcn_kernarg_segment_ptr(); asm volatile("" : "+s"(ws_), "+s"(in_)); \
+#define CASE_BEGIN() { int b_ = blk0, w_ = wave0, g_ = grid0; asm volatile("" : "+s"(b_), "+s"(w_), "+s"(g_)); F.blk = b_; F.wave = w_; F.G = g_; } frame_refresh(F); unsigned long long ws_ = (unsigned long long)args.ws, in_ = (unsigned long long)__builtin_amdgcn_kernarg_segment_ptr(); asm volatile("" : "+s"(ws_), "+s"(in_)); \
         unsigned char* ws = (unsigned char*)(GAS unsigned char*)ws_; F.ws = ws; F.in = (const __attribute__((address_space(4))) cfp_t*)in_; \
-        float* X = (float*)(ws + WS_X); bf16_t* H = (bf16_t*)(ws + WS_H); bf16_t* H2 = (bf16_t*)(ws + WS_H2); \
+        float* X = (float*)(ws + WS_X); bf16_t* H = (bf16_t*)(ws + WS_H); bf16_t* H2 = (bf16_t*)(ws + WS_H2); bf16_t* HN = (bf16_t*)(ws + WS_HN); (void)HN; \
         const float* modl = (const float*)(ws + WS_MOD) + l * 3 * 6 * D; const float* xs0 = l == 0 ? ((const float*)F.in[0]) : X; const float* xs1 = l == 0 ? ((const float*)F.in[1]) : X + (size_t)MP * D; \
         (void)X; (void)H; (void)H2; (void)modl; (void)xs0; (void)xs1
 #pragma unroll 1
     for (int ph = lo; ph < hi; ++ph) {
         int l = 0, kind;
-        if (ph == 0) kind = 0; else if (ph == 28) kind = 12;
-        else { l = ph < 8 ? 0 : ph < 15 ? 1 : ph < 21 ? 2 : 3; const int j = ph - (l == 0 ? 1 : l == 1 ? 8 : l == 2 ? 15 : 21), n = l == 2 ? 1 : 2;
-            kind = j == 0 ? 1 : j <= n ? (l == 0 ? 1 + j : l == 1 ? 3 + j : l == 2 ? 6 : 6 + j) : j == n + 1 ? 9 : j == n + 2 ? 13 : j == n + 3 ? 10 : 11; }
-        const int reps = (kind == MK_REP_KIND || (MK_REP_KIND == 1 && kind == 13)) ? 1 + MK_REP_N : 1;
+        if (ph == 0) kind = 0; else if (ph == 1) kind = 1;
+        else { l = ph < 7 ? 0 : ph < 12 ? 1 : ph < 16 ? 2 : 3; const int j = ph - (l == 0 ? 2 : l == 1 ? 7 : l == 2 ? 12 : 16), n = l == 2 ? 1 : 2;
+            kind = j < n ? (l == 0 ? 2 + j : l == 1 ? 4 + j : l == 2 ? 6 : 7 + j) : j == n ? 9 : j == n + 1 ? 10 : 11; }
+        const int reps = (kind == MK_REP_KIND) ? 1 + MK_REP_N : 1;
 #pragma unroll 1
         for (int rep = 0; rep < reps; ++rep) {
-        if (rep > 0) xcd_barrier(bar);
+        if (rep > 0) xcd_barrier(bar, wave0 == 0 && pg8::lane_id() == 0);
         switch (kind) {
         case 0: if (EN(0)) { CASE_BEGIN(); p0_prologue(F); } break;
-        case 1: if (EN(1)) { CASE_BEGIN(); norm_phase(F, xs0, xs1, ((const float*)F.in[8]) + l * D, modl, 0, H); } break;
-        case 13: if (EN(1)) { CASE_BEGIN(); norm_phase(F, X, X + (size_t)MP * D, ((const float*)F.in[9]) + l * D, modl, 3, H); } break;
-        case 2: if (EN(2)) { CASE_BEGIN(); Order<48, 6, 0, D, D> S; S.init(F.G, F.blk, H, ws + WS_WQKV);
-                EpiQKV E{(bf16_t*)(ws + WS_Q), (bf16_t*)(ws + WS_KB), (bf16_t*)(ws + WS_VT), F.out + OUT_NK, F.out + OUT_NV, (const float*)(ws + WS_ROPE)};
-                pg8::gemm_phase<D, D, D / 64>(F.lds, S, E); } break;
+        case 1: if (EN(1)) { CASE_BEGIN(); norm_phase(F, xs0, xs1, ((const float*)F.in[8]), modl, 0, HN); } break;
+        case 2: if (EN(2)) { CASE_BEGIN(); Order<48, 6, 0, D, D> S; S.init(F.G, F.blk, HN, ws + WS_WQKV);
+                EpiQKV E{{ws, l, 0}};
+                pg8::gemm_phase<D, D, D / 64>(F.lds, S, E, F.wave); } break;
         case 3: if (EN(3)) { CASE_BEGIN(); attn_phase(F, (const bf16_t*)(ws + WS_Q), (const bf16_t*)(ws + WS_KB), (const bf16_t*)(ws + WS_VT), (const bf16_t*)(ws + WS_CK), (const bf16_t*)(ws + WS_CVT), ((const float*)F.in[13]), H); } break;
-        case 4: if (EN(4)) { CASE_BEGIN(); Order<48, 8, 0, D, D> S; S.init(F.G, F.blk, H, ws + WS_WSGI);
-                EpiSgu E{(bf16_t*)(ws + WS_U), (bf16_t*)(ws + WS_V), (f32x2*)(ws + WS_STATS)};
-                pg8::gemm_phase<D, D, D / 64>(F.lds, S, E); } break;
+        case 4: if (EN(4)) { CASE_BEGIN(); Order<48, 8, 0, D, D> S; S.init(F.G, F.blk, HN, ws + WS_WSGI);
+                EpiSgu E{{ws, l, 0}};
+                pg8::gemm_phase<D, D, D / 64>(F.lds, S, E, F.wave); } break;
         case 5: if (EN(5)) { CASE_BEGIN(); sgu_phase(F, (const bf16_t*)(ws + WS_U), (const bf16_t*)(ws + WS_V), (const f32x2*)(ws + WS_STATS), ((const float*)F.in[15]), (const bf16_t*)(ws + WS_WS), ((const float*)F.in[17]), H); } break;
-        case 6: if (EN(6)) { CASE_BEGIN(); OrderSc S{F.blk, (const char*)H, (const char*)(ws + WS_WSCI)};
-                EpiSc E{(f32x4*)(ws + WS_YB) + (size_t)F.blk * 2 * 16 * 512, H2, ((const float*)F.in[20]), XCH};
-                pg8::gemm_phase<D, D, D / 64>(F.lds, S, E); } break;
-        case 7: if (EN(7)) { CASE_BEGIN(); OrderFn1 S{F.G, F.blk, (const char*)(ws + WS_A1), (const char*)H};
-                EpiFn1 E{(bf16_t*)(ws + WS_YT)};
-                pg8::gemm_phase<256, D, 4>(F.lds, S, E); } break;
-        case 8: if (EN(8)) { CASE_BEGIN(); EpiBf16 E{H, D};
-                if (F.blk < 64) { OrderFn2 S{F.blk, 1, (const char*)(ws + WS_A2S), (const char*)(ws + WS_YT)}; pg8::gemm_phase<2 * TS, 2 * TS, 2 * TS / 64>(F.lds, S, E); }
-                else { OrderFn2 S{F.blk, 0, (const char*)(ws + WS_A2P), (const char*)(ws + WS_YT)}; pg8::gemm_phase<2 * TP, 2 * TP, 2 * TP / 64>(F.lds, S, E); } } break;
+        case 6: if (EN(6)) { CASE_BEGIN(); OrderSc S{F.blk, (const char*)HN, (const char*)(ws + WS_WSCI)};
+                EpiSc E{{ws, l, F.blk}};
+                pg8::gemm_phase<D, D, D / 64>(F.lds, S, E, F.wave); } break;
+        case 7: if (EN(7)) { CASE_BEGIN(); OrderFn1 S{F.G, F.blk, (const char*)(ws + WS_A1), (const char*)HN};
+                EpiFn1 E{{ws, l, 0}};
+                pg8::gemm_phase<256, D, 4>(F.lds, S, E, F.wave); } break;
+        case 8: if (EN(8)) { CASE_BEGIN(); EpiBf16 E{{ws, l, 0}};
+                if (F.blk < 64) { OrderFn2 S{F.blk, 1, (const char*)(ws + WS_A2S), (const char*)(ws + WS_YT)}; pg8::gemm_phase<2 * TS, 2 * TS, 2 * TS / 64>(F.lds, S, E, F.wave); }
+                else { OrderFn2 S{F.blk, 0, (const char*)(ws + WS_A2P), (const char*)(ws + WS_YT)}; pg8::gemm_phase<2 * TP, 2 * TP, 2 * TP / 64>(F.lds, S, E, F.wave); } } break;
         case 9: if (EN(9)) { CASE_BEGIN(); const bf16_t* mix_in = l == 2 ? H2 : H;
                 const bf16_t* wout = (const bf16_t*)(ws + (l == 0 ? WS_WO : l == 1 ? WS_WSGO : l == 2 ? WS_WSCO : WS_WFNO));
                 Order<48, 4, 0, D, D> S; S.init(F.G, F.blk, mix_in, wout);
-                EpiRes E{xs0, xs1, rep == 0 ? X : (float*)(ws + WS_TOTAL), modl, 2};
-                pg8::gemm_phase<D, D, D / 64>(F.lds, S, E); } break;
-        case 10: if (EN(11)) { CASE_BEGIN(); Order<50, 22, 1, D, D> S; S.init(F.G, F.blk, H, ws + WS_WUP + l * WUP_BYTES);
-                EpiUp E{(bf16_t*)(ws + WS_ACT), ((const float*)F.in[24]) + (size_t)l * 3 * 2 * DFF, XCH};
-                pg8::gemm_phase<D, D, D / 64>(F.lds, S, E); } break;
-        case 11: if (EN(12)) { CASE_BEGIN(); Order<48, 4, 0, DFF, DFF> S; S.init(F.G, F.blk, ws + WS_ACT, ws + WS_WDN + l * WDN_BYTES);
-                EpiRes E{X, X + (size_t)MP * D, rep == 0 ? X : (float*)(ws + WS_TOTAL), modl, 5};
-                pg8::gemm_phase<DFF, DFF, DFF / 64>(F.lds, S, E); } break;
-        default: if (EN(13)) { CASE_BEGIN(); final_phase(F, X, ((const float*)F.in[10]), F.out); } break;
-        }
-        }
-        if (ph + 1 < hi) xcd_barrier(bar);
+                EpiResNorm<false> E{{ws, l, rep ? 2 : 0}};
+                pg8::gemm_phase<D, D, D / 64>(F.lds, S, E, F.wave); } break;
+        case 10: if (EN(11)) { CASE_BEGIN(); Order<50, 22, 1, D, D> S; S.init(F.G, F.blk, HN, ws + WS_WUP + l * WUP_BYTES);
+                EpiUp E{{ws, l, 0}};
+                pg8::gemm_phase<D, D, D / 64>(F.lds, S, E, F.wave); } break;
+        default: if (EN(12)) { CASE_BEGIN(); Order<48, 4, 0, DFF, DFF> S; S.init(F.G, F.blk, ws + WS_ACT, ws + WS_WDN + l * WDN_BYTES);
+                if (l < 3) { EpiResNorm<false> E{{ws, l, 1 | (rep ? 2 : 0)}}; pg8::gemm_phase<DFF, DFF, DFF / 64>(F.lds, S, E, F.wave); }
+                else { EpiResNorm<true> E{{ws, l, 1 | (rep ? 2 : 0)}}; pg8::gemm_phase<DFF, DFF, DFF / 64>(F.lds, S, E, F.wave); } } break;
+        }
+        }
+        if (ph + 1 < hi) xcd_barrier(bar, wave0 == 0 && pg8::lane_id() == 0);
     }
 }
 
```
